# Performance work log

Hardware: AMD Instinct MI355X
Metric: run time of the kernel (lower is better)

## Reference

```python
"""One inference step (DEPTH layers) of a hybrid causal decoder: parallel GLA + dilated sliding-window attention branches merged by per-channel sigmoid gates, ConvFFN channel mixer, DeepNorm post-LayerNorm, Gemma-3n style per-layer input embeddings.

Inputs (in order):
  x_prompt (BATCH, SEQ, D_MODEL), x_sample (DEC_BATCH, DEC_SEQ, D_MODEL)
  p_prompt (DEPTH, BATCH, SEQ, 256), p_sample (DEPTH, DEC_BATCH, DEC_SEQ, 256)
  state_gla (DEPTH, DEC_BATCH, GLA_HEADS, GLA_DK, GLA_DV)   recurrent GLA matrix state
  cache_conv (DEPTH, DEC_BATCH, CONV_W-1, D_FF)              last up-projected rows of the ConvFFN conv branch
  cache_kv_w128 / cache_kv_w512 / cache_kv_w2048 (DEPTH, DEC_BATCH, min(W, PAST_LEN), 2, DIL_HEADS, DIL_HD)
      last min(W, PAST_LEN) rotary keys (index 0) and values (index 1) of each dilated head group, oldest first
  then the weights.
Outputs (tuple):
  y_prompt (BATCH, SEQ, D_MODEL), y_sample (DEC_BATCH, DEC_SEQ, D_MODEL),
  gla_state_prompt (DEPTH, BATCH, H, DK, DV), gla_state_sample (DEPTH, DEC_BATCH, H, DK, DV),
  conv_prompt (DEPTH, BATCH, CONV_W-1, D_FF), conv_sample (DEPTH, DEC_BATCH, CONV_W-1, D_FF),
  kv_w128_prompt, kv_w512_prompt, kv_w2048_prompt (DEPTH, BATCH, min(W, SEQ), 2, DIL_HEADS, DIL_HD),
  kv_w128_sample, kv_w512_sample, kv_w2048_sample (DEPTH, DEC_BATCH, DEC_SEQ, 2, DIL_HEADS, DIL_HD)
      (new rows to append to each window buffer, dropping its oldest DEC_SEQ rows).
"""
import jax, jax.numpy as jnp
from jax import lax
import numpy as np

D_MODEL = 1024
BATCH = 2
SEQ = 8192
DEPTH = 1
DEC_BATCH = 128
DEC_SEQ = 8
PAST_LEN = 8192

GLA_HEADS = 4
GLA_DK = D_MODEL // 2 // GLA_HEADS
GLA_DV = D_MODEL // GLA_HEADS
GLA_QK = GLA_HEADS * GLA_DK
GLA_V = GLA_HEADS * GLA_DV
GLA_RANK = 16
GLA_NORMALIZER = 16.0
GLA_CHUNK = 16
DIL_GROUPS = ((128, 1), (512, 4), (2048, 16))
N_GROUPS = len(DIL_GROUPS)
DIL_HEADS = 8
DIL_HD = 64
DIL_WIDTH = DIL_HEADS * DIL_HD
DIL_QKV = N_GROUPS * DIL_WIDTH
Q_BLOCK = 128
ROPE_THETA = 10000.0
D_FF = (8 * D_MODEL // 3 + 127) // 128 * 128
CONV_W = 3
PLE_DIM = 256
ALPHA = (2.0 * DEPTH) ** 0.25
BETA = (8.0 * DEPTH) ** -0.25
NORM_EPS = 1e-5
IN_SPLITS = (GLA_QK, GLA_QK, GLA_V, GLA_V, GLA_RANK, DIL_QKV, DIL_QKV, DIL_QKV, D_MODEL, D_MODEL)
IN_COLS = sum(IN_SPLITS)
SPLIT_AT = tuple(int(s) for s in np.cumsum(IN_SPLITS)[:-1])


def layer_norm(x, g, b):
    xf = x.astype(jnp.float32)
    mu = jnp.mean(xf, -1, keepdims=True)
    var = jnp.mean(jnp.square(xf - mu), -1, keepdims=True)
    y = (xf - mu) * lax.rsqrt(var + NORM_EPS) * g.astype(jnp.float32) + b.astype(jnp.float32)
    return y.astype(x.dtype)


def rope(x, pos):
    half = x.shape[-1] // 2
    inv = ROPE_THETA ** (-jnp.arange(half, dtype=jnp.float32) / half)
    ang = pos.astype(jnp.float32)[:, None] * inv[None, :]
    cos = jnp.cos(ang)[None, :, None, :]
    sin = jnp.sin(ang)[None, :, None, :]
    xf = x.astype(jnp.float32)
    x1, x2 = xf[..., :half], xf[..., half:]
    return jnp.concatenate([x1 * cos - x2 * sin, x2 * cos + x1 * sin], -1).astype(x.dtype)


def gla_recurrence(q, k, v, logd, s0):
    B, T, H, _ = q.shape
    DV = v.shape[-1]
    C = GLA_CHUNK
    pad = (-T) % C
    n = (T + pad) // C

    def blocks(a):
        a = jnp.pad(a.astype(jnp.float32), ((0, 0), (0, pad), (0, 0), (0, 0)))
        return a.reshape(B, n, C, H, a.shape[-1]).transpose(1, 0, 3, 2, 4)

    qc, kc, vc, gc = blocks(q), blocks(k), blocks(v), blocks(logd)
    causal = jnp.tril(jnp.ones((C, C), bool))

    def step(S, inp):
        qb, kb, vb, gb = inp
        b = jnp.cumsum(gb, axis=2)
        rel = jnp.where(causal[None, None, :, :, None],
                        b[:, :, :, None, :] - b[:, :, None, :, :], -jnp.inf)
        A = jnp.einsum('bhtk,bhsk,bhtsk->bhts', qb, kb, jnp.exp(rel))
        o = jnp.einsum('bhtk,bhkv->bhtv', qb * jnp.exp(b), S) + jnp.einsum('bhts,bhsv->bhtv', A, vb)
        b_last = b[:, :, -1, :]
        S = jnp.exp(b_last)[..., None] * S + jnp.einsum(
            'bhsk,bhsv->bhkv', kb * jnp.exp(b_last[:, :, None, :] - b), vb)
        return S, o

    S, o = lax.scan(step, s0.astype(jnp.float32), (qc, kc, vc, gc))
    o = o.transpose(1, 0, 3, 2, 4).reshape(B, n * C, H, DV)[:, :T]
    return o, S


def dilated_attention(qs, ks, vs, offsets, block):
    B, T, H, hd = qs[0].shape
    nb = T // block
    scale = DIL_HD ** -0.5

    def one_block(bi):
        t0 = bi * block
        outs, lses = [], []
        for (w, r), q, k, v, off in zip(DIL_GROUPS, qs, ks, vs, offsets):
            n_keys = w // r + 1
            qb = lax.dynamic_slice_in_dim(q, t0, block, axis=1).astype(jnp.float32)
            idx = off + t0 + jnp.arange(block)[:, None] - r * jnp.arange(n_keys)[None, :]
            valid = idx >= 0
            idx = jnp.maximum(idx, 0)
            kg = jnp.take(k, idx, axis=1).astype(jnp.float32)
            vg = jnp.take(v, idx, axis=1).astype(jnp.float32)
            s = jnp.einsum('bthd,btnhd->bthn', qb, kg) * scale
            s = jnp.where(valid[None, :, None, :], s, -1e30)
            m = jnp.max(s, -1, keepdims=True)
            pe = jnp.exp(s - m)
            den = jnp.sum(pe, -1)
            outs.append(jnp.einsum('bthn,btnhd->bthd', pe, vg) / den[..., None])
            lses.append(m[..., 0] + jnp.log(den))
        wts = jax.nn.softmax(jnp.stack(lses, 0), axis=0)
        return jnp.sum(wts[..., None] * jnp.stack(outs, 0), axis=0)

    out = lax.map(one_block, jnp.arange(nb))
    return out.transpose(1, 0, 2, 3, 4).reshape(B, T, H, hd)


def conv_ffn(x, conv_prev, w_up, conv_w, conv_b, w_down):
    a, u = jnp.split(x @ w_up, 2, axis=-1)
    T = a.shape[1]
    ext = jnp.concatenate([conv_prev.astype(a.dtype), a], axis=1)
    c = conv_b
    for j in range(CONV_W):
        c = c + conv_w[j] * ext[:, j:j + T]
    y = (jax.nn.gelu(c, approximate=False) * u) @ w_down
    return y, ext[:, T:]


def trunk_layer(x, pe, pos, s0, conv_prev, kv_cache, q_block,
                w_in, w_gk_b, b_gk, gla_norm, w_br_gla, w_br_dil, w_out, ln1_g, ln1_b,
                w_up, conv_w, conv_b, w_down, ln2_g, ln2_b, w_ple_gate, w_ple_proj, ln3_g, ln3_b):
    B, T, _ = x.shape
    h = x @ w_in
    gq, gk, gv, gg, g_lr, dq, dk, dv, gate_a, gate_b = jnp.split(h, SPLIT_AT, axis=-1)

    logd = jax.nn.log_sigmoid((g_lr @ w_gk_b + b_gk).astype(jnp.float32)) / GLA_NORMALIZER
    o, S = gla_recurrence(gq.reshape(B, T, GLA_HEADS, GLA_DK) * (GLA_DK ** -0.5),
                          gk.reshape(B, T, GLA_HEADS, GLA_DK),
                          gv.reshape(B, T, GLA_HEADS, GLA_DV),
                          logd.reshape(B, T, GLA_HEADS, GLA_DK), s0)
    o = o * lax.rsqrt(jnp.mean(jnp.square(o), -1, keepdims=True) + NORM_EPS) * gla_norm.astype(jnp.float32)
    o = o * jax.nn.silu(gg.reshape(B, T, GLA_HEADS, GLA_DV).astype(jnp.float32))
    ya = o.reshape(B, T, GLA_V).astype(x.dtype) @ w_br_gla

    dq = dq.reshape(B, T, N_GROUPS, DIL_HEADS, DIL_HD)
    dk = dk.reshape(B, T, N_GROUPS, DIL_HEADS, DIL_HD)
    dv = dv.reshape(B, T, N_GROUPS, DIL_HEADS, DIL_HD)
    qs = [rope(dq[:, :, g], pos) for g in range(N_GROUPS)]
    ks = [rope(dk[:, :, g], pos) for g in range(N_GROUPS)]
    vs = [dv[:, :, g] for g in range(N_GROUPS)]
    if kv_cache is None:
        keys, vals, offs = ks, vs, [0] * N_GROUPS
        new_kv = [jnp.stack([k, v], 2)[:, -min(w, T):] for (w, _), k, v in zip(DIL_GROUPS, ks, vs)]
    else:
        keys = [jnp.concatenate([c[:, :, 0].astype(k.dtype), k], 1) for c, k in zip(kv_cache, ks)]
        vals = [jnp.concatenate([c[:, :, 1].astype(v.dtype), v], 1) for c, v in zip(kv_cache, vs)]
        offs = [c.shape[1] for c in kv_cache]
        new_kv = [jnp.stack([k, v], 2) for k, v in zip(ks, vs)]
    yb = dilated_attention(qs, keys, vals, offs, q_block)
    yb = yb.reshape(B, T, DIL_WIDTH).astype(x.dtype) @ w_br_dil

    m = jax.nn.sigmoid(gate_a) * ya + jax.nn.sigmoid(gate_b) * yb
    x = layer_norm(ALPHA * x + m @ w_out, ln1_g, ln1_b)

    f, conv_new = conv_ffn(x, conv_prev, w_up, conv_w, conv_b, w_down)
    x = layer_norm(ALPHA * x + f, ln2_g, ln2_b)

    x = layer_norm(ALPHA * x + jax.nn.sigmoid(x @ w_ple_gate) * (pe @ w_ple_proj), ln3_g, ln3_b)
    return x, S.astype(s0.dtype), conv_new, new_kv


def setup_inputs(seed: int = 0) -> dict:
    key = jax.random.key(seed)
    ks = jax.random.split(key, 28)
    f32 = jnp.float32

    def nrm(k, shape, scale=1.0):
        return jax.random.normal(k, shape, f32) * scale

    n_kv = [min(w, PAST_LEN) for w, _ in DIL_GROUPS]
    return {
        'x_prompt': nrm(ks[0], (BATCH, SEQ, D_MODEL)),
        'x_sample': nrm(ks[1], (DEC_BATCH, DEC_SEQ, D_MODEL)),
        'p_prompt': nrm(ks[2], (DEPTH, BATCH, SEQ, PLE_DIM)),
        'p_sample': nrm(ks[3], (DEPTH, DEC_BATCH, DEC_SEQ, PLE_DIM)),
        'state_gla': nrm(ks[4], (DEPTH, DEC_BATCH, GLA_HEADS, GLA_DK, GLA_DV), 0.5),
        'cache_conv': nrm(ks[5], (DEPTH, DEC_BATCH, CONV_W - 1, D_FF)),
        'cache_kv_w128': nrm(ks[6], (DEPTH, DEC_BATCH, n_kv[0], 2, DIL_HEADS, DIL_HD)),
        'cache_kv_w512': nrm(ks[7], (DEPTH, DEC_BATCH, n_kv[1], 2, DIL_HEADS, DIL_HD)),
        'cache_kv_w2048': nrm(ks[8], (DEPTH, DEC_BATCH, n_kv[2], 2, DIL_HEADS, DIL_HD)),
        'w_in': nrm(ks[9], (DEPTH, D_MODEL, IN_COLS), D_MODEL ** -0.5),
        'w_gk_b': nrm(ks[10], (DEPTH, GLA_RANK, GLA_QK), GLA_RANK ** -0.5),
        'b_gk': nrm(ks[11], (DEPTH, GLA_QK), 0.1),
        'gla_norm': 1.0 + nrm(ks[12], (DEPTH, GLA_DV), 0.02),
        'w_br_gla': nrm(ks[13], (DEPTH, GLA_V, D_MODEL), GLA_V ** -0.5),
        'w_br_dil': nrm(ks[14], (DEPTH, DIL_WIDTH, D_MODEL), DIL_WIDTH ** -0.5),
        'w_out': nrm(ks[15], (DEPTH, D_MODEL, D_MODEL), BETA * D_MODEL ** -0.5),
        'ln1_g': 1.0 + nrm(ks[16], (DEPTH, D_MODEL), 0.02),
        'ln1_b': nrm(ks[17], (DEPTH, D_MODEL), 0.02),
        'w_up': nrm(ks[18], (DEPTH, D_MODEL, 2 * D_FF), D_MODEL ** -0.5),
        'conv_w': nrm(ks[19], (DEPTH, CONV_W, D_FF), CONV_W ** -0.5),
        'conv_b': nrm(ks[20], (DEPTH, D_FF), 0.02),
        'w_down': nrm(ks[21], (DEPTH, D_FF, D_MODEL), BETA * D_FF ** -0.5),
        'ln2_g': 1.0 + nrm(ks[22], (DEPTH, D_MODEL), 0.02),
        'ln2_b': nrm(ks[23], (DEPTH, D_MODEL), 0.02),
        'w_ple_gate': nrm(ks[24], (DEPTH, D_MODEL, D_MODEL), D_MODEL ** -0.5),
        'w_ple_proj': nrm(ks[25], (DEPTH, PLE_DIM, D_MODEL), BETA * PLE_DIM ** -0.5),
        'ln3_g': 1.0 + nrm(ks[26], (DEPTH, D_MODEL), 0.02),
        'ln3_b': nrm(ks[27], (DEPTH, D_MODEL), 0.02),
    }


def reference(x_prompt, x_sample, p_prompt, p_sample, state_gla, cache_conv,
              cache_kv_w128, cache_kv_w512, cache_kv_w2048,
              w_in, w_gk_b, b_gk, gla_norm, w_br_gla, w_br_dil, w_out, ln1_g, ln1_b,
              w_up, conv_w, conv_b, w_down, ln2_g, ln2_b, w_ple_gate, w_ple_proj, ln3_g, ln3_b):
    Bp, Tp, _ = x_prompt.shape
    Ts = x_sample.shape[1]
    pos_p = jnp.arange(Tp, dtype=jnp.int32)
    pos_s = PAST_LEN + jnp.arange(Ts, dtype=jnp.int32)
    y_prompt, y_sample = x_prompt, x_sample
    gla_p, gla_s, conv_p, conv_s = [], [], [], []
    kv_p = [[] for _ in range(N_GROUPS)]
    kv_s = [[] for _ in range(N_GROUPS)]
    for i in range(DEPTH):
        lw = (w_in[i], w_gk_b[i], b_gk[i], gla_norm[i], w_br_gla[i], w_br_dil[i], w_out[i],
              ln1_g[i], ln1_b[i], w_up[i], conv_w[i], conv_b[i], w_down[i], ln2_g[i], ln2_b[i],
              w_ple_gate[i], w_ple_proj[i], ln3_g[i], ln3_b[i])
        s0 = jnp.zeros((Bp, GLA_HEADS, GLA_DK, GLA_DV), state_gla.dtype)
        c0 = jnp.zeros((Bp, CONV_W - 1, D_FF), x_prompt.dtype)
        y_prompt, sp, cp, kvp = trunk_layer(y_prompt, p_prompt[i], pos_p, s0, c0, None, Q_BLOCK, *lw)
        y_sample, ss, cs, kvs = trunk_layer(
            y_sample, p_sample[i], pos_s, state_gla[i], cache_conv[i],
            (cache_kv_w128[i], cache_kv_w512[i], cache_kv_w2048[i]), 1, *lw)
        gla_p.append(sp)
        gla_s.append(ss)
        conv_p.append(cp)
        conv_s.append(cs)
        for g in range(N_GROUPS):
            kv_p[g].append(kvp[g])
            kv_s[g].append(kvs[g])
    return (y_prompt, y_sample, jnp.stack(gla_p), jnp.stack(gla_s), jnp.stack(conv_p), jnp.stack(conv_s),
            jnp.stack(kv_p[0]), jnp.stack(kv_p[1]), jnp.stack(kv_p[2]),
            jnp.stack(kv_s[0]), jnp.stack(kv_s[1]), jnp.stack(kv_s[2]))
```

## Files before the change

### kernel.hip

```cpp
#include <hip/hip_runtime.h>
#include <cstdio>
#include <cstdint>
#define GAS __attribute__((address_space(1)))
#define LAS __attribute__((address_space(3)))
namespace pg8 {
#define PG8_LAS __attribute__((address_space(3)))
typedef unsigned short bf16_t;
typedef short bf16x8 __attribute__((ext_vector_type(8)));
typedef float f32x4 __attribute__((ext_vector_type(4)));
typedef unsigned u32x4 __attribute__((ext_vector_type(4)));
constexpr int BM = 256, BK = 64, HALF = 128, HTB = HALF * BK * 2  , STAGE_BYTES = 8 * HTB, NXCD = 8, WGM = 8;

__host__ __device__ __forceinline__ int lds_byte(int r, int c) { const int st = (r >> 4) * 2 + (c >> 5), rr = r & 15, cc = c & 31, ob = rr * 64 + cc * 2; return st * 1024 + (ob ^ (((ob >> 9) & 1) << 5)); }
__host__ __device__ __forceinline__ void stage_rc(int b, int& R, int& C) { const int st = b / 1024, sb = b % 1024, swz = sb ^ (((sb >> 9) & 1) << 5); R = (st >> 1) * 16 + swz / 64; C = (st & 1) * 32 + (swz % 64) / 2; }
__host__ __device__ __forceinline__ int perm32(int rho) { const int n = rho >> 4, i = rho & 15; return 8 * (i >> 2) + 4 * n + (i & 3); }

struct Unit { int pm, pn; };
struct Gemm { const bf16_t* A; const bf16_t* Bt; int M, N, K; };

struct StaticOrder {
    int nM, nN, nwg, G, c;
    __host__ __device__ void init(int M, int N, int G_, int c_) { nM = M / BM; nN = N / BM; nwg = nM * nN; G = G_; c = c_; }
    __host__ __device__ bool next(int i, Unit& u) const {
        const long L = (long)i * G + c; if (L >= nwg) return false;
        int wgid = (int)L; { const int q = nwg / NXCD, r = nwg % NXCD, xcd = wgid % NXCD, off = wgid / NXCD; wgid = (xcd < r ? xcd * (q + 1) : r * (q + 1) + (xcd - r) * q) + off; }
        const int nig = WGM * nN, gid = wgid / nig, fm = gid * WGM, gsz = (nM - fm) < WGM ? (nM - fm) : WGM;
        u.pm = fm + ((wgid % nig) % gsz); u.pn = (wgid % nig) / gsz; return true;
    }
    __device__ __forceinline__ void a_ready(const Unit&) const {}
    __device__ __forceinline__ void done(const Unit&) const {}
};

__device__ __forceinline__ unsigned cvt_pk_bf16(float lo, float hi) { unsigned r; asm volatile("v_cvt_pk_bf16_f32 %0, %1, %2" : "=v"(r) : "v"(lo), "v"(hi)); return r; }
typedef float f32x2 __attribute__((ext_vector_type(2)));
__device__ __forceinline__ f32x2 gelu_pk(f32x2 v) {
    const f32x2 av = __builtin_elementwise_abs(v), d = av * 0.2316418882f + 1.0f;
    f32x2 t; t.x = __builtin_amdgcn_rcpf(d.x); t.y = __builtin_amdgcn_rcpf(d.y);
    f32x2 q = t * 0.5307027145f + (-0.7265760135f); q = q * t + 0.7107068705f; q = q * t + (-0.142248368f); q = q * t + 0.127414796f; q = q * t;
    const f32x2 s = (v * v) * (-0.72134752044f);
    f32x2 e; e.x = __builtin_amdgcn_exp2f(s.x); e.y = __builtin_amdgcn_exp2f(s.y);
    const f32x2 m = v * (q * e), r = v - m;
    f32x2 o; o.x = v.x < 0.f ? m.x : r.x; o.y = v.y < 0.f ? m.y : r.y; return o;
}
template <class Epi, class Sched, bool ALIGN_EPI = false, bool SP2 = false>
__device__ __forceinline__ void gemm_phase(PG8_LAS unsigned char* lds, const Gemm g, const Sched& S, const Epi& E) {
    const int tid = threadIdx.x, wid = __builtin_amdgcn_readfirstlane(tid >> 6), lane = tid & 63, wr = wid >> 2, wc = wid & 3, fr = lane & 15, fq = lane >> 4;
    const int K = g.K, nt = K / BK;
    unsigned voffA[2], voffB[2];
#pragma unroll
    for (int i = 0; i < 2; ++i) { int R, C; stage_rc(tid * 16 + i * 8192, R, C); const int Rb = Epi::PERM ? ((R & ~31) + perm32(R & 31)) : R;
        voffA[i] = (unsigned)(R * K + C) * 2u; voffB[i] = (unsigned)(Rb * K + C) * 2u; }
    const size_t kstep = (size_t)(BK * 2);
    const size_t hstep = (size_t)HALF * K * 2;
    const size_t tstep = 2 * hstep;
    const unsigned ldsw = (unsigned)wid * 1024u;
    const int aoff = lds_byte(wr * 64 + fr, fq * 8), boff = lds_byte(wc * 32 + fr, fq * 8);
#define PG8_SA(b, h) (((b) * 2 + (h)) * HTB)
#define PG8_SB(b, h) ((4 + (b) * 2 + (h)) * HTB)
#define PG8_STAGE(bufoff, gbase, voff) do { _Pragma("unroll") for (int _i = 0; _i < 2; ++_i) \
        __builtin_amdgcn_global_load_lds((const unsigned*)((const char*)(gbase) + (voff)[_i]), (PG8_LAS unsigned*)(lds + (bufoff) + ldsw + _i * 8192), 16, 0, 0); } while (0)
#define PG8_LDA(dst, b, h) do { _Pragma("unroll") for (int m = 0; m < 4; ++m) _Pragma("unroll") for (int k = 0; k < 2; ++k) dst[m][k] = *(const PG8_LAS bf16x8*)(lds + PG8_SA(b, h) + aoff + m * 2048 + k * 1024); } while (0)
#define PG8_LDB(dst, b, h) do { _Pragma("unroll") for (int n = 0; n < 2; ++n) _Pragma("unroll") for (int k = 0; k < 2; ++k) dst[n][k] = *(const PG8_LAS bf16x8*)(lds + PG8_SB(b, h) + boff + n * 2048 + k * 1024); } while (0)
#define PG8_MMA(ai, bj, At, Bt) do { __builtin_amdgcn_s_setprio(1); _Pragma("unroll") for (int m = 0; m < 4; ++m) _Pragma("unroll") for (int n = 0; n < 2; ++n) _Pragma("unroll") for (int k = 0; k < 2; ++k) \
        acc[ai][bj][m][n] = __builtin_amdgcn_mfma_f32_16x16x32_bf16(Bt[n][k], At[m][k], acc[ai][bj][m][n], 0, 0, 0); __builtin_amdgcn_s_setprio(0); } while (0)
#define PG8_WAIT_V(n) asm volatile("s_waitcnt vmcnt(" #n ")" ::: "memory")
#define PG8_WAIT_L(n) asm volatile("s_waitcnt lgkmcnt(" #n ")" ::: "memory")
#define PG8_BAR __builtin_amdgcn_s_barrier()
#define PG8_SCHED __builtin_amdgcn_sched_barrier(0)
    Unit cur, nxt; int ui = 0;
    if (!S.next(0, cur)) return;
    f32x4 acc[2][2][4][2];
#pragma unroll
    for (int a = 0; a < 2; ++a)
#pragma unroll
        for (int b = 0; b < 2; ++b)
#pragma unroll
            for (int m = 0; m < 4; ++m)
#pragma unroll
                for (int n = 0; n < 2; ++n) acc[a][b][m][n] = (f32x4){0.f, 0.f, 0.f, 0.f};
    bf16x8 At[4][2], B0[2][2], B1[2][2];
    const char* cA = (const char*)g.A + (size_t)cur.pm * tstep; const char* cB = (const char*)g.Bt + (size_t)cur.pn * tstep;
    S.a_ready(cur);
    if constexpr (SP2) {
        PG8_STAGE(PG8_SB(0, 0), cB, voffB); PG8_STAGE(PG8_SB(0, 1), cB + hstep, voffB); PG8_STAGE(PG8_SA(0, 0), cA, voffA); PG8_STAGE(PG8_SA(0, 1), cA + hstep, voffA);
        if (wr == 1) PG8_BAR;
        PG8_WAIT_V(2); PG8_BAR;
        PG8_STAGE(PG8_SB(1, 0), cB + kstep, voffB); PG8_STAGE(PG8_SA(1, 0), cA + kstep, voffA); PG8_STAGE(PG8_SB(1, 1), cB + hstep + kstep, voffB);
        PG8_WAIT_V(6); PG8_BAR;
    } else {
        PG8_STAGE(PG8_SB(0, 0), cB, voffB); PG8_STAGE(PG8_SA(0, 0), cA, voffA); PG8_STAGE(PG8_SB(0, 1), cB + hstep, voffB); PG8_STAGE(PG8_SA(0, 1), cA + hstep, voffA);
        if (wr == 1) PG8_BAR;
        PG8_WAIT_V(4); PG8_BAR;
        PG8_STAGE(PG8_SB(1, 0), cB + kstep, voffB); PG8_STAGE(PG8_SA(1, 0), cA + kstep, voffA); PG8_STAGE(PG8_SB(1, 1), cB + hstep + kstep, voffB);
        PG8_WAIT_V(6); PG8_BAR;
    }
    for (;;) {
        const bool has_next = S.next(ui + 1, nxt);
        const char* nA = has_next ? (const char*)g.A + (size_t)nxt.pm * tstep : cA; const char* nB = has_next ? (const char*)g.Bt + (size_t)nxt.pn * tstep : cB;
        for (int t = 0; t < nt; t += 2) {
            const bool last = (t == nt - 2);
            const char* a1 = cA + (size_t)(t + 1) * kstep;
            const char* a2 = last ? nA : cA + (size_t)(t + 2) * kstep; const char* b2 = last ? nB : cB + (size_t)(t + 2) * kstep;
            const char* a3 = a2 + kstep; const char* b3 = b2 + kstep;
            if (last && has_next) S.a_ready(nxt);
            if constexpr (SP2) {
            PG8_LDB(B0, 0, 0); PG8_LDB(B1, 0, 1); PG8_SCHED; PG8_LDA(At, 0, 0); PG8_STAGE(PG8_SA(1, 1), a1 + hstep, voffA);
            PG8_WAIT_V(8); PG8_WAIT_L(0); PG8_BAR; PG8_MMA(0, 0, At, B0); PG8_MMA(0, 1, At, B1); PG8_BAR; PG8_SCHED;
            PG8_LDA(At, 0, 1); PG8_STAGE(PG8_SB(0, 0), b2, voffB); PG8_STAGE(PG8_SB(0, 1), b2 + hstep, voffB); PG8_STAGE(PG8_SA(0, 0), a2, voffA);
            PG8_WAIT_V(8); PG8_WAIT_L(0); PG8_BAR; PG8_MMA(1, 0, At, B0); PG8_MMA(1, 1, At, B1); PG8_BAR; PG8_SCHED;
            PG8_LDB(B0, 1, 0); PG8_LDB(B1, 1, 1); PG8_SCHED; PG8_LDA(At, 1, 0); PG8_STAGE(PG8_SA(0, 1), a2 + hstep, voffA);
            PG8_WAIT_V(8); PG8_WAIT_L(0); PG8_BAR; PG8_MMA(0, 0, At, B0); PG8_MMA(0, 1, At, B1); PG8_BAR; PG8_SCHED;
            PG8_LDA(At, 1, 1); PG8_STAGE(PG8_SB(1, 0), b3, voffB); PG8_STAGE(PG8_SB(1, 1), b3 + hstep, voffB); PG8_STAGE(PG8_SA(1, 0), a3, voffA);
            PG8_WAIT_V(8); PG8_WAIT_L(0); PG8_BAR; PG8_MMA(1, 0, At, B0); PG8_MMA(1, 1, At, B1); PG8_BAR; PG8_SCHED;
            } else {
            PG8_LDB(B0, 0, 0); PG8_SCHED; PG8_LDA(At, 0, 0); PG8_STAGE(PG8_SA(1, 1), a1 + hstep, voffA);
            PG8_WAIT_L(8); PG8_BAR; PG8_WAIT_L(0); PG8_MMA(0, 0, At, B0); PG8_BAR; PG8_SCHED;
            PG8_LDB(B1, 0, 1); PG8_STAGE(PG8_SB(0, 0), b2, voffB);
            PG8_BAR; PG8_WAIT_L(0); PG8_MMA(0, 1, At, B1); PG8_BAR;
            PG8_LDA(At, 0, 1); PG8_STAGE(PG8_SA(0, 0), a2, voffA);
            PG8_BAR; PG8_WAIT_L(0); PG8_MMA(1, 0, At, B0); PG8_BAR; PG8_SCHED;
            PG8_STAGE(PG8_SB(0, 1), b2 + hstep, voffB);
            PG8_WAIT_V(6); PG8_BAR; PG8_MMA(1, 1, At, B1); PG8_BAR;
            PG8_LDB(B0, 1, 0); PG8_SCHED; PG8_LDA(At, 1, 0); PG8_STAGE(PG8_SA(0, 1), a2 + hstep, voffA);
            PG8_WAIT_L(8); PG8_BAR; PG8_WAIT_L(0); PG8_MMA(0, 0, At, B0); PG8_BAR; PG8_SCHED;
            PG8_LDB(B1, 1, 1); PG8_STAGE(PG8_SB(1, 0), b3, voffB);
            PG8_BAR; PG8_WAIT_L(0); PG8_MMA(0, 1, At, B1); PG8_BAR;
            PG8_LDA(At, 1, 1); PG8_STAGE(PG8_SA(1, 0), a3, voffA);
            PG8_BAR; PG8_WAIT_L(0); PG8_MMA(1, 0, At, B0); PG8_BAR; PG8_SCHED;
            PG8_STAGE(PG8_SB(1, 1), b3 + hstep, voffB);
            PG8_WAIT_V(6); PG8_BAR; PG8_MMA(1, 1, At, B1); PG8_BAR;
            }
        }
        if constexpr (ALIGN_EPI) { if (wr == 0) PG8_BAR; }
        if constexpr (!Epi::AFTER_DRAIN) { E(acc, cur, wr, wc, fr, fq); S.done(cur); }
        if (!has_next) break;
#pragma unroll
        for (int a = 0; a < 2; ++a)
#pragma unroll
            for (int b = 0; b < 2; ++b)
#pragma unroll
                for (int m = 0; m < 4; ++m)
#pragma unroll
                    for (int n = 0; n < 2; ++n) acc[a][b][m][n] = (f32x4){0.f, 0.f, 0.f, 0.f};
        cur = nxt; cA = nA; cB = nB; ++ui;
        if constexpr (ALIGN_EPI) { if (wr == 1) PG8_BAR; }
    }
    PG8_WAIT_V(0);
    if constexpr (!ALIGN_EPI) { if (wr == 0) PG8_BAR; }
    PG8_BAR;
    if constexpr (Epi::AFTER_DRAIN) { E.fused(acc, cur, wr, wc, fr, fq, lds, wid, lane); S.done(cur); }
#undef PG8_SA
#undef PG8_SB
#undef PG8_STAGE
#undef PG8_LDA
#undef PG8_LDB
#undef PG8_MMA
#undef PG8_WAIT_V
#undef PG8_WAIT_L
#undef PG8_BAR
#undef PG8_SCHED
}
}
#define RLX_AGENT __ATOMIC_RELAXED, __HIP_MEMORY_SCOPE_AGENT
#define XB_TMO      128
#define XB_XCNT(j)  (256  + 64 * (j))
#define XB_XSUB(j)  (1280 + 64 * (j))
#define XB_XGEN(j)  (2304 + 64 * (j))
#define XB_TOP      3328
#define XB_TOPGEN   3392
#define XCD_BAR_WORDS 3456
#define XB_SPIN_CAP (1u << 18)

__device__ __forceinline__ unsigned xb_ld(unsigned* p)              { return __hip_atomic_load(p, __ATOMIC_RELAXED, __HIP_MEMORY_SCOPE_AGENT); }
__device__ __forceinline__ unsigned xb_add(unsigned* p, unsigned v) { return __hip_atomic_fetch_add(p, v, __ATOMIC_RELAXED, __HIP_MEMORY_SCOPE_AGENT); }
__device__ __forceinline__ unsigned xb_xcc_id() { return (unsigned)__builtin_amdgcn_s_getreg((3 << 11) | 20) & 0xFu; }
#define XB_SPIN(cond, bar) do { unsigned _sp = 0; while (cond) { __builtin_amdgcn_s_sleep(1); \
    if ((++_sp & 255u) == 0u) { if (xb_ld(&(bar)[XB_TMO])) break; if (_sp > XB_SPIN_CAP) { atomicAdd(&(bar)[XB_TMO], 1u); break; } } } } while (0)

struct XcdBarrier {
    unsigned* bar; unsigned x;
    volatile LAS unsigned* st;
};

__device__ __forceinline__ XcdBarrier xcd_barrier_post(unsigned* bar, volatile LAS unsigned* st) {
    XcdBarrier b; b.bar = bar; b.x = xb_xcc_id(); b.st = st;
    if (threadIdx.x == 0) (void)xb_add(&bar[XB_XCNT(b.x)], 1u);
    return b;
}
__device__ __forceinline__ void xcd_barrier_complete(unsigned* bar, unsigned x, unsigned& nloc, unsigned& nx) {
    const unsigned G = gridDim.x * gridDim.y * gridDim.z;
    unsigned sum, cnt, mine, sp = 0u;
    for (;;) {
        sum = 0u; cnt = 0u; mine = 0u;
#pragma unroll
        for (unsigned j = 0; j < 16; ++j) { const unsigned c = xb_ld(&bar[XB_XCNT(j)]); sum += c; cnt += (c > 0u) ? 1u : 0u; mine = (j == x) ? c : mine; }
        if (sum == G) break;
        __builtin_amdgcn_s_sleep(1);
        if ((++sp & 255u) == 0u) { if (xb_ld(&bar[XB_TMO])) break; if (sp > XB_SPIN_CAP) { atomicAdd(&bar[XB_TMO], 1u); break; } }
    }
    nloc = mine > 0u ? mine : 1u; nx = cnt > 0u ? cnt : 1u;
}

__device__ __forceinline__ void xcd_barrier(const XcdBarrier& b) {
    asm volatile("s_waitcnt vmcnt(0)" ::: "memory");
    __syncthreads();
    if (threadIdx.x == 0) {
        unsigned* bar = b.bar;
        __builtin_amdgcn_s_waitcnt(0);
        unsigned nloc = b.st[0], nx = b.st[1];
        if (nloc == 0u) { xcd_barrier_complete(bar, b.x, nloc, nx); b.st[0] = nloc; b.st[1] = nx; }
        const unsigned old = xb_add(&bar[XB_XSUB(b.x)], 1u);
        const unsigned gen = old / nloc;
        if (old + 1u == (gen + 1u) * nloc) {
            __builtin_amdgcn_fence(__ATOMIC_RELEASE, "agent");
            asm volatile("s_waitcnt vmcnt(0)" ::: "memory");
            const unsigned og = xb_add(&bar[XB_TOP], 1u);
            const unsigned tg = og / nx;
            if (og + 1u == (tg + 1u) * nx) xb_add(&bar[XB_TOPGEN], 1u);
            else XB_SPIN(xb_ld(&bar[XB_TOPGEN]) == tg, bar);
            __builtin_amdgcn_fence(__ATOMIC_ACQUIRE, "agent");
            xb_add(&bar[XB_XGEN(b.x)], 1u);
            asm volatile("s_waitcnt vmcnt(0)" ::: "memory");
        } else {
            XB_SPIN(xb_ld(&bar[XB_XGEN(b.x)]) == gen, bar);
            __builtin_amdgcn_fence(__ATOMIC_ACQUIRE, "agent");
            asm volatile("s_waitcnt vmcnt(0)" ::: "memory");
        }
    }
    __syncthreads();
}

typedef unsigned short bf16;
typedef unsigned u32x4 __attribute__((ext_vector_type(4)));
typedef unsigned u32x2 __attribute__((ext_vector_type(2)));
typedef float f32x4 __attribute__((ext_vector_type(4)));
typedef float f32x2 __attribute__((ext_vector_type(2)));
typedef short bf16x8 __attribute__((ext_vector_type(8)));
typedef short v4s __attribute__((ext_vector_type(4)));
typedef __bf16 bf16x2v __attribute__((ext_vector_type(2)));

constexpr int NWAVES = 8, NTHREADS = 512;
constexpr int DM = 1024, MP = 16384, MSMP = 1024, MROWS = 17408, TP = 8192;
constexpr int HLD = 9728;
constexpr int NIN = 9984;
constexpr int C_GQ = 0, C_GK = 512, C_GV = 1024, C_GG = 2048, C_DQ = 3072, C_DK = 4608, C_DV = 6144, C_GA = 7680, C_GB = 8704;
constexpr int FF = 2816;
constexpr float ALPHA = 1.189207115002721f;
constexpr float LN_EPS = 1e-5f;
constexpr float QSCALE_GLA = 0.08838834764831845f;
constexpr float QSCALE_DIL = 0.125f * 1.4426950408889634f;

constexpr size_t MiB = 1u << 20;
constexpr size_t WS_CTL = 0, CTL_ZERO_BYTES = 1 * MiB;
constexpr size_t WS_RCOS = 2 * MiB, WS_RSIN = 4 * MiB;
constexpr size_t WS_BIN = 8 * MiB, WS_BBG = 28 * MiB, WS_BBD = 30 * MiB, WS_BOUT = 31 * MiB, WS_BUP = 33 * MiB, WS_BDN = 44 * MiB, WS_BPG = 50 * MiB, WS_BPP = 52 * MiB;
constexpr size_t WS_XB = 64 * MiB, WS_PEB = 98 * MiB, WS_GLR = 107 * MiB, WS_DC = 109 * MiB, WS_LSE = 110 * MiB;
constexpr size_t WS_H = 128 * MiB, WS_LBUF = 452 * MiB, WS_SBUF = 484 * MiB, WS_OAT = 500 * MiB, WS_OD = 552 * MiB, WS_OG = 570 * MiB;
constexpr size_t WS_T = 604 * MiB, WS_MB = 672 * MiB, WS_R = 706 * MiB, WS_X1 = 774 * MiB, WS_X1B = 842 * MiB, WS_AB = 876 * MiB, WS_HM = 970 * MiB;
constexpr size_t WS_X2 = 1064 * MiB, WS_X2B = 1132 * MiB, WS_PP = 1166 * MiB, WS_END = 1234 * MiB;
static_assert(WS_BIN + (size_t)NIN * DM * 2 <= WS_BBG && WS_H + (size_t)MROWS * HLD * 2 <= WS_LBUF && WS_AB + (size_t)MROWS * FF * 2 <= WS_HM && WS_HM + (size_t)MROWS * FF * 2 <= WS_X2, "ws map");
constexpr int CW_BAR = 4096;

constexpr size_t OFF_Y = 0, OFF_GSP = 17825792, OFF_GSS = 18087936, OFF_CP = 34865152, OFF_CS = 34876416;
constexpr size_t OFF_KVP0 = 35597312, OFF_KVP1 = 35859456, OFF_KVP2 = 36908032, OFF_KVS0 = 41102336, OFF_KVS1 = 42150912, OFF_KVS2 = 43199488, OUT_TOTAL = 44248064;

constexpr int LDS_BYTES = 159744;
constexpr int LDS_MISC = 158720;

__device__ __forceinline__ unsigned pkbf(float lo, float hi) { f32x2 v = {lo, hi}; bf16x2v b = __builtin_convertvector(v, bf16x2v); return __builtin_bit_cast(unsigned, b); }
__device__ __forceinline__ bf16 f2bf(float x) { return (bf16)(pkbf(x, 0.f) & 0xffffu); }
__device__ __forceinline__ float bf2f(bf16 v) { return __uint_as_float((unsigned)v << 16); }
__device__ __forceinline__ float bflo(unsigned w) { return __uint_as_float(w << 16); }
__device__ __forceinline__ float bfhi(unsigned w) { return __uint_as_float(w & 0xffff0000u); }
__device__ __forceinline__ float sigm(float x) { return 1.0f / (1.0f + __expf(-x)); }
__device__ __forceinline__ float logsig16(float z) { return (fminf(z, 0.f) - __logf(1.0f + __expf(-fabsf(z)))) * 0.0625f; }
#define MFMA16(a, b, c) __builtin_amdgcn_mfma_f32_16x16x32_bf16((a), (b), (c), 0, 0, 0)
__device__ __forceinline__ bf16x8 ld_tr(const LAS unsigned char* base, int pitch, int k0, int colbyte0, int lane) {
    const int g = lane >> 4, q = (lane & 15) >> 2, p = lane & 3;
    const LAS unsigned char* a0 = base + (k0 + 8 * g + q) * pitch + colbyte0 + 8 * p;
    const v4s lo = __builtin_amdgcn_ds_read_tr16_b64_v4i16((LAS v4s*)a0);
    const v4s hi = __builtin_amdgcn_ds_read_tr16_b64_v4i16((LAS v4s*)(a0 + 4 * pitch));
    return (bf16x8){lo[0], lo[1], lo[2], lo[3], hi[0], hi[1], hi[2], hi[3]};
}
__device__ __forceinline__ bf16x8 pack8(const f32x4 a, const f32x4 b) {
    u32x4 w; w.x = pkbf(a[0], a[1]); w.y = pkbf(a[2], a[3]); w.z = pkbf(b[0], b[1]); w.w = pkbf(b[2], b[3]); return __builtin_bit_cast(bf16x8, w);
}

namespace pg8 {
struct EpiIn {
    static constexpr bool PERM = true, AFTER_DRAIN = false;
    bf16_t* H; float* GLR; const float* rcos; const float* rsin; float* out;
    __device__ __forceinline__ void operator()(const f32x4 (&acc)[2][2][4][2], const Unit& u, int wr, int wc, int fr, int fq) const {
        const int pn = u.pn;
        const int rowb = u.pm * BM + wr * 64 + fr;
        const int cb = wc * 32 + 8 * fq;
        if (pn == 38) {
            if (cb < 16) {
#pragma unroll
                for (int ai = 0; ai < 2; ++ai)
#pragma unroll
                    for (int m = 0; m < 4; ++m) { float* gp = GLR + (size_t)(rowb + ai * HALF + m * 16) * 16 + cb; *(f32x4*)gp = acc[ai][0][m][0]; *(f32x4*)(gp + 4) = acc[ai][0][m][1]; }
            }
            return;
        }
        const int mode = pn < 2 ? 0 : pn < 8 ? 1 : pn < 12 ? 2 : pn < 18 ? 3 : pn < 24 ? 4 : pn < 30 ? 5 : 6;
        const bool sample = u.pm >= 64;
        const int kvsel = (mode == 5) ? 1 : 0;
        const int pnr = (mode == 5) ? pn - 24 : pn - 18;
        const int g = pnr >> 1;
        const int W = 128 << (2 * g);
        const size_t offs = (g == 0) ? OFF_KVS0 : (g == 1) ? OFF_KVS1 : OFF_KVS2;
        const size_t offp = (g == 0) ? OFF_KVP0 : (g == 1) ? OFF_KVP1 : OFF_KVP2;
#pragma unroll
        for (int ai = 0; ai < 2; ++ai)
#pragma unroll
            for (int m = 0; m < 4; ++m) {
                const int row = rowb + ai * HALF + m * 16;
                bf16_t* hp = H + (size_t)row * HLD + pn * BM + cb;
                const int t = sample ? (row & 7) : (row & 8191);
                const int pos = sample ? 8192 + t : t;
                const int bidx = sample ? ((row - MP) >> 3) : (row >> 13);
                float* kvp = nullptr;
                if (mode == 4 || mode == 5) {
                    if (sample) kvp = out + offs + ((size_t)(bidx * 8 + t) * 2 + kvsel) * 512;
                    else if (t >= 8192 - W) kvp = out + offp + ((size_t)(bidx * W + (t - (8192 - W))) * 2 + kvsel) * 512;
                }
#pragma unroll
                for (int bj = 0; bj < 2; ++bj) {
                    f32x4 v0 = acc[ai][bj][m][0], v1 = acc[ai][bj][m][1];
                    const int cc = bj * HALF + cb;
                    const int hh = (pnr & 1) * 4 + (cc >> 6);
                    if (mode == 0) { v0 = v0 * QSCALE_GLA; v1 = v1 * QSCALE_GLA; }
                    else if (mode == 2) {
#pragma unroll
                        for (int e = 0; e < 4; ++e) { v0[e] = v0[e] * sigm(v0[e]); v1[e] = v1[e] * sigm(v1[e]); }
                    } else if (mode == 6) {
#pragma unroll
                        for (int e = 0; e < 4; ++e) { v0[e] = sigm(v0[e]); v1[e] = sigm(v1[e]); }
                    } else if (mode == 3 || mode == 4) {
                        const int i0 = (cc & 63) >> 1;
                        const f32x4 cs = *(const f32x4*)(rcos + pos * 32 + i0), sn = *(const f32x4*)(rsin + pos * 32 + i0);
                        const f32x4 x1 = {v0[0], v0[2], v1[0], v1[2]}, x2 = {v0[1], v0[3], v1[1], v1[3]};
                        f32x4 y1 = x1 * cs - x2 * sn, y2 = x2 * cs + x1 * sn;
                        if (mode == 4) { if (kvp) { float* o = kvp + hh * 64 + i0; *(f32x4*)o = y1; *(f32x4*)(o + 32) = y2; } }
                        else { y1 = y1 * QSCALE_DIL; y2 = y2 * QSCALE_DIL; }
                        v0 = (f32x4){y1[0], y2[0], y1[1], y2[1]}; v1 = (f32x4){y1[2], y2[2], y1[3], y2[3]};
                    } else if (mode == 5) {
                        if (kvp) { float* o = kvp + hh * 64 + (cc & 63); *(f32x4*)o = v0; *(f32x4*)(o + 4) = v1; }
                    }
                    u32x4 w; w.x = pkbf(v0[0], v0[1]); w.y = pkbf(v0[2], v0[3]); w.z = pkbf(v1[0], v1[1]); w.w = pkbf(v1[2], v1[3]);
                    *(u32x4*)(hp + bj * HALF) = w;
                }
            }
    }
};
struct EpiGateT {
    static constexpr bool PERM = true, AFTER_DRAIN = false;
    const bf16_t* G; int gld; float* T;
    __device__ __forceinline__ void operator()(const f32x4 (&acc)[2][2][4][2], const Unit& u, int wr, int wc, int fr, int fq) const {
        const int rowb = u.pm * BM + wr * 64 + fr, col0 = u.pn * BM + wc * 32 + 8 * fq;
#pragma unroll
        for (int ai = 0; ai < 2; ++ai)
#pragma unroll
            for (int m = 0; m < 4; ++m) { const size_t row = rowb + ai * HALF + m * 16;
#pragma unroll
                for (int bj = 0; bj < 2; ++bj) { const int c = col0 + bj * HALF; const u32x4 gw = *(const u32x4*)(G + row * gld + c);
                    f32x4 v0 = acc[ai][bj][m][0], v1 = acc[ai][bj][m][1];
                    v0 = v0 * (f32x4){bflo(gw.x), bfhi(gw.x), bflo(gw.y), bfhi(gw.y)}; v1 = v1 * (f32x4){bflo(gw.z), bfhi(gw.z), bflo(gw.w), bfhi(gw.w)};
                    float* tp = T + row * DM + c; *(f32x4*)tp = v0; *(f32x4*)(tp + 4) = v1; } }
    }
};
struct EpiGateM {
    static constexpr bool PERM = true, AFTER_DRAIN = false;
    const bf16_t* G; int gld; const float* T; bf16_t* O;
    __device__ __forceinline__ void operator()(const f32x4 (&acc)[2][2][4][2], const Unit& u, int wr, int wc, int fr, int fq) const {
        const int rowb = u.pm * BM + wr * 64 + fr, col0 = u.pn * BM + wc * 32 + 8 * fq;
#pragma unroll
        for (int ai = 0; ai < 2; ++ai)
#pragma unroll
            for (int m = 0; m < 4; ++m) { const size_t row = rowb + ai * HALF + m * 16;
#pragma unroll
                for (int bj = 0; bj < 2; ++bj) { const int c = col0 + bj * HALF; const u32x4 gw = *(const u32x4*)(G + row * gld + c);
                    const float* tp = T + row * DM + c; const f32x4 t0 = *(const f32x4*)tp, t1 = *(const f32x4*)(tp + 4);
                    f32x4 v0 = acc[ai][bj][m][0], v1 = acc[ai][bj][m][1];
                    v0 = t0 + v0 * (f32x4){bflo(gw.x), bfhi(gw.x), bflo(gw.y), bfhi(gw.y)}; v1 = t1 + v1 * (f32x4){bflo(gw.z), bfhi(gw.z), bflo(gw.w), bfhi(gw.w)};
                    u32x4 w; w.x = pkbf(v0[0], v0[1]); w.y = pkbf(v0[2], v0[3]); w.z = pkbf(v1[0], v1[1]); w.w = pkbf(v1[2], v1[3]);
                    *(u32x4*)(O + row * DM + c) = w; } }
    }
};
struct EpiRes {
    static constexpr bool PERM = true, AFTER_DRAIN = false;
    const float* resP; const float* resS; float* R;
    __device__ __forceinline__ void operator()(const f32x4 (&acc)[2][2][4][2], const Unit& u, int wr, int wc, int fr, int fq) const {
        const int rowb = u.pm * BM + wr * 64 + fr, col0 = u.pn * BM + wc * 32 + 8 * fq;
        const float* rb = (u.pm >= 64) ? resS - (size_t)MP * DM : resP;
#pragma unroll
        for (int ai = 0; ai < 2; ++ai)
#pragma unroll
            for (int m = 0; m < 4; ++m) { const size_t row = rowb + ai * HALF + m * 16;
#pragma unroll
                for (int bj = 0; bj < 2; ++bj) { const int c = col0 + bj * HALF; const float* xp = rb + row * DM + c;
                    const f32x4 x0 = *(const f32x4*)xp, x1 = *(const f32x4*)(xp + 4);
                    float* rp = R + row * DM + c; *(f32x4*)rp = x0 * ALPHA + acc[ai][bj][m][0]; *(f32x4*)(rp + 4) = x1 * ALPHA + acc[ai][bj][m][1]; } }
    }
};
struct EpiF32 {
    static constexpr bool PERM = true, AFTER_DRAIN = false;
    float* O;
    __device__ __forceinline__ void operator()(const f32x4 (&acc)[2][2][4][2], const Unit& u, int wr, int wc, int fr, int fq) const {
        const int rowb = u.pm * BM + wr * 64 + fr, col0 = u.pn * BM + wc * 32 + 8 * fq;
#pragma unroll
        for (int ai = 0; ai < 2; ++ai)
#pragma unroll
            for (int m = 0; m < 4; ++m) { const size_t row = rowb + ai * HALF + m * 16;
#pragma unroll
                for (int bj = 0; bj < 2; ++bj) { float* rp = O + row * DM + col0 + bj * HALF; *(f32x4*)rp = acc[ai][bj][m][0]; *(f32x4*)(rp + 4) = acc[ai][bj][m][1]; } }
    }
};
struct EpiPle {
    static constexpr bool PERM = true, AFTER_DRAIN = false;
    const float* X2; const float* PP; float* R;
    __device__ __forceinline__ void operator()(const f32x4 (&acc)[2][2][4][2], const Unit& u, int wr, int wc, int fr, int fq) const {
        const int rowb = u.pm * BM + wr * 64 + fr, col0 = u.pn * BM + wc * 32 + 8 * fq;
#pragma unroll
        for (int ai = 0; ai < 2; ++ai)
#pragma unroll
            for (int m = 0; m < 4; ++m) { const size_t row = rowb + ai * HALF + m * 16;
#pragma unroll
                for (int bj = 0; bj < 2; ++bj) { const size_t o = row * DM + col0 + bj * HALF;
                    const f32x4 x0 = *(const f32x4*)(X2 + o), x1 = *(const f32x4*)(X2 + o + 4), p0 = *(const f32x4*)(PP + o), p1 = *(const f32x4*)(PP + o + 4);
                    f32x4 a0 = acc[ai][bj][m][0], a1 = acc[ai][bj][m][1];
#pragma unroll
                    for (int e = 0; e < 4; ++e) { a0[e] = sigm(a0[e]); a1[e] = sigm(a1[e]); }
                    *(f32x4*)(R + o) = x0 * ALPHA + a0 * p0; *(f32x4*)(R + o + 4) = x1 * ALPHA + a1 * p1; } }
    }
};
struct EpiA {
    static constexpr bool PERM = true, AFTER_DRAIN = false;
    bf16_t* AB; float* out;
    __device__ __forceinline__ void operator()(const f32x4 (&acc)[2][2][4][2], const Unit& u, int wr, int wc, int fr, int fq) const {
        const int rowb = u.pm * BM + wr * 64 + fr, col0 = u.pn * BM + wc * 32 + 8 * fq;
        const bool sample = u.pm >= 64;
#pragma unroll
        for (int ai = 0; ai < 2; ++ai)
#pragma unroll
            for (int m = 0; m < 4; ++m) { const int row = rowb + ai * HALF + m * 16;
                float* cp = nullptr;
                if (sample) { const int t = row & 7; if (t >= 6) cp = out + OFF_CS + ((size_t)((row - MP) >> 3) * 2 + (t - 6)) * FF; }
                else { const int t = row & 8191; if (t >= 8190) cp = out + OFF_CP + ((size_t)(row >> 13) * 2 + (t - 8190)) * FF; }
#pragma unroll
                for (int bj = 0; bj < 2; ++bj) { const int c = col0 + bj * HALF; const f32x4 v0 = acc[ai][bj][m][0], v1 = acc[ai][bj][m][1];
                    if (cp) { *(f32x4*)(cp + c) = v0; *(f32x4*)(cp + c + 4) = v1; }
                    u32x4 w; w.x = pkbf(v0[0], v0[1]); w.y = pkbf(v0[2], v0[3]); w.z = pkbf(v1[0], v1[1]); w.w = pkbf(v1[2], v1[3]);
                    *(u32x4*)(AB + (size_t)row * FF + c) = w; } }
    }
};
struct EpiU {
    static constexpr bool PERM = true, AFTER_DRAIN = false;
    const bf16_t* AB; const float* cprev; const float* cw; const float* cbias; bf16_t* HM;
    __device__ __forceinline__ void ld8(const bf16_t* p, f32x4& a, f32x4& b) const { const u32x4 w = *(const u32x4*)p; a = (f32x4){bflo(w.x), bfhi(w.x), bflo(w.y), bfhi(w.y)}; b = (f32x4){bflo(w.z), bfhi(w.z), bflo(w.w), bfhi(w.w)}; }
    __device__ __forceinline__ void operator()(const f32x4 (&acc)[2][2][4][2], const Unit& u, int wr, int wc, int fr, int fq) const {
        const int rowb = u.pm * BM + wr * 64 + fr, col0 = u.pn * BM + wc * 32 + 8 * fq;
        const bool sample = u.pm >= 64;
#pragma unroll
        for (int bj = 0; bj < 2; ++bj) {
            const int c = col0 + bj * HALF;
            const f32x4 w0a = *(const f32x4*)(cw + c), w0b = *(const f32x4*)(cw + c + 4), w1a = *(const f32x4*)(cw + FF + c), w1b = *(const f32x4*)(cw + FF + c + 4);
            const f32x4 w2a = *(const f32x4*)(cw + 2 * FF + c), w2b = *(const f32x4*)(cw + 2 * FF + c + 4), cba = *(const f32x4*)(cbias + c), cbb = *(const f32x4*)(cbias + c + 4);
#pragma unroll
            for (int ai = 0; ai < 2; ++ai)
#pragma unroll
                for (int m = 0; m < 4; ++m) { const int row = rowb + ai * HALF + m * 16; const int t = sample ? (row & 7) : (row & 8191);
                    f32x4 a0a, a0b, a1a = {0.f, 0.f, 0.f, 0.f}, a1b = a1a, a2a = a1a, a2b = a1a;
                    ld8(AB + (size_t)row * FF + c, a0a, a0b);
                    if (t >= 1) ld8(AB + (size_t)(row - 1) * FF + c, a1a, a1b);
                    else if (sample) { const float* p = cprev + ((size_t)((row - MP) >> 3) * 2 + 1) * FF + c; a1a = *(const f32x4*)p; a1b = *(const f32x4*)(p + 4); }
                    if (t >= 2) ld8(AB + (size_t)(row - 2) * FF + c, a2a, a2b);
                    else if (sample) { const float* p = cprev + ((size_t)((row - MP) >> 3) * 2 + t) * FF + c; a2a = *(const f32x4*)p; a2b = *(const f32x4*)(p + 4); }
                    const f32x4 ca = cba + w0a * a2a + w1a * a1a + w2a * a0a, cbv = cbb + w0b * a2b + w1b * a1b + w2b * a0b;
                    const f32x2 g0 = gelu_pk((f32x2){ca[0], ca[1]}), g1 = gelu_pk((f32x2){ca[2], ca[3]}), g2 = gelu_pk((f32x2){cbv[0], cbv[1]}), g3 = gelu_pk((f32x2){cbv[2], cbv[3]});
                    const f32x4 u0 = acc[ai][bj][m][0], u1 = acc[ai][bj][m][1];
                    u32x4 w; w.x = pkbf(g0.x * u0[0], g0.y * u0[1]); w.y = pkbf(g1.x * u0[2], g1.y * u0[3]); w.z = pkbf(g2.x * u1[0], g2.y * u1[1]); w.w = pkbf(g3.x * u1[2], g3.y * u1[3]);
                    *(u32x4*)(HM + (size_t)row * FF + c) = w; }
        }
    }
};
}

__device__ const float kRopeInv[32] = {
    1.000000000e+00f, 7.498942614e-01f, 5.623413324e-01f, 4.216965139e-01f, 3.162277639e-01f, 2.371373773e-01f, 1.778279394e-01f, 1.333521307e-01f,
    1.000000015e-01f, 7.498941571e-02f, 5.623413250e-02f, 4.216965288e-02f, 3.162277490e-02f, 2.371373773e-02f, 1.778279431e-02f, 1.333521493e-02f,
    9.999999776e-03f, 7.498941850e-03f, 5.623413250e-03f, 4.216964822e-03f, 3.162277630e-03f, 2.371373586e-03f, 1.778279431e-03f, 1.333521446e-03f,
    1.000000047e-03f, 7.498942432e-04f, 5.623413017e-04f, 4.216965172e-04f, 3.162277571e-04f, 2.371373703e-04f, 1.778279402e-04f, 1.333521504e-04f};

__device__ __forceinline__ int win_dst(int ns) {
    if (ns < 3072) return ns;
    if (ns < 3088) return 9728 + (ns - 3072);
    const int c = ns - 16;
    if (c < 6144) { const int hb = c & ~63, d = c & 63; return hb + 2 * (d & 31) + (d >> 5); }
    return c;
}
template <bool MAPIN>
__device__ __forceinline__ void transpose_item(const float* W, int K, int N, bf16* WT, LAS float* scr, int item, int lane) {
    const int nblk = (N + 31) / 32, kb = item / nblk, nb = item % nblk, k0 = 64 * kb, n0 = 32 * nb;
    const bool okr = (n0 + (lane & 31)) < N;
#pragma unroll 8
    for (int i = 0; i < 32; ++i) { const int kk = 2 * i + (lane >> 5); scr[kk * 33 + (lane & 31)] = okr ? W[(size_t)(k0 + kk) * N + n0 + (lane & 31)] : 0.f; }
    asm volatile("s_waitcnt lgkmcnt(0)" ::: "memory");
    const int c = lane & 7;
#pragma unroll
    for (int j = 0; j < 4; ++j) { const int n = (lane >> 3) + 8 * j; const LAS float* s = scr + (8 * c) * 33 + n;
        u32x4 o; o.x = pkbf(s[0 * 33], s[1 * 33]); o.y = pkbf(s[2 * 33], s[3 * 33]); o.z = pkbf(s[4 * 33], s[5 * 33]); o.w = pkbf(s[6 * 33], s[7 * 33]);
        const int ns = n0 + n;
        if (ns < N) { const int dr = MAPIN ? win_dst(ns) : ns; *(u32x4*)(WT + (size_t)dr * K + k0 + 8 * c) = o; } }
    asm volatile("s_waitcnt lgkmcnt(0)" ::: "memory");
}
__device__ __forceinline__ void row_to_bf16(const float* src, bf16* dst, int ncol, int lane) {
    for (int c = lane * 4; c < ncol; c += 256) { const f32x4 v = *(const f32x4*)(src + c); u32x2 w; w.x = pkbf(v[0], v[1]); w.y = pkbf(v[2], v[3]); *(u32x2*)(dst + c) = w; }
}
__device__ __forceinline__ void ln_pass(const float* R, const float* gam, const float* bet, float* of32, bf16* obf, int gw, int ngw, int lane) {
    f32x4 gv[4], bv[4];
#pragma unroll
    for (int j = 0; j < 4; ++j) { gv[j] = *(const f32x4*)(gam + 4 * lane + 256 * j); bv[j] = *(const f32x4*)(bet + 4 * lane + 256 * j); }
    for (int row = gw; row < MROWS; row += ngw) {
        const float* xr = R + (size_t)row * DM + 4 * lane;
        f32x4 v[4]; float s = 0.f;
#pragma unroll
        for (int j = 0; j < 4; ++j) { v[j] = *(const f32x4*)(xr + 256 * j); s += (v[j][0] + v[j][1]) + (v[j][2] + v[j][3]); }
#pragma unroll
        for (int o = 1; o < 64; o <<= 1) s += __shfl_xor(s, o);
        const float mean = s * (1.f / DM); float s2 = 0.f;
#pragma unroll
        for (int j = 0; j < 4; ++j) { v[j] = v[j] - mean; s2 += (v[j][0] * v[j][0] + v[j][1] * v[j][1]) + (v[j][2] * v[j][2] + v[j][3] * v[j][3]); }
#pragma unroll
        for (int o = 1; o < 64; o <<= 1) s2 += __shfl_xor(s2, o);
        const float rstd = 1.0f / sqrtf(s2 * (1.f / DM) + LN_EPS);
#pragma unroll
        for (int j = 0; j < 4; ++j) { const f32x4 y = v[j] * rstd * gv[j] + bv[j];
            if (of32) *(f32x4*)(of32 + (size_t)row * DM + 4 * lane + 256 * j) = y;
            if (obf) { u32x2 w; w.x = pkbf(y[0], y[1]); w.y = pkbf(y[2], y[3]); *(u32x2*)(obf + (size_t)row * DM + 4 * lane + 256 * j) = w; } }
    }
}

constexpr int AT_PITCH = 144, AT_VOFF = 272 * 144;
__device__ __forceinline__ void attn_softmax(f32x4 (&sc)[5][2], int kbase, int kq, int klo, int khi, int g4, bf16x8 (&pf)[5], float& lsum, float& mx) {
    float m = -INFINITY;
#pragma unroll
    for (int ks = 0; ks < 5; ++ks)
#pragma unroll
        for (int be = 0; be < 2; ++be)
#pragma unroll
            for (int i = 0; i < 4; ++i) { const int key = kbase + 32 * ks + 8 * g4 + 4 * be + i; const bool ok = (key <= kq) && (key + 128 >= kq) && (key >= klo) && (key < khi);
                const float s = ok ? sc[ks][be][i] : -INFINITY; sc[ks][be][i] = s; m = fmaxf(m, s); }
    m = fmaxf(m, __shfl_xor(m, 16)); m = fmaxf(m, __shfl_xor(m, 32));
    float l = 0.f;
#pragma unroll
    for (int ks = 0; ks < 5; ++ks) {
#pragma unroll
        for (int be = 0; be < 2; ++be)
#pragma unroll
            for (int i = 0; i < 4; ++i) { const float p = __builtin_amdgcn_exp2f(sc[ks][be][i] - m); sc[ks][be][i] = p; l += p; }
        pf[ks] = pack8(sc[ks][0], sc[ks][1]);
    }
    l += __shfl_xor(l, 16); l += __shfl_xor(l, 32);
    lsum = l; mx = m;
}

__device__ __forceinline__ void attn_prompt_unit(LAS unsigned char* lds, int unit, const bf16* H, bf16* OAT, float* LSE, int tid, int lane, int wid) {
    const int g = unit >> 10, rem = unit & 1023, b = rem >> 9, rem2 = rem & 511, h = rem2 >> 6, x = rem2 & 63;
    const int sh = 2 * g, r = 1 << sh;
    const int nqb = 64 >> sh;
    const int c = x / nqb, qb = x % nqb;
    const int rowbase = b * TP;
    const int jk0 = 128 * qb - 128;
    const int colk = C_DK + g * 512 + h * 64, colv = C_DV + g * 512 + h * 64, colq = C_DQ + g * 512 + h * 64;
#pragma unroll
    for (int i = 0; i < 8; ++i) {
        const int p = tid + 512 * i, kv = p >> 11, rr = (p & 2047) >> 3, pc = p & 7;
        const int jk = jk0 + rr;
        u32x4 val = {0u, 0u, 0u, 0u};
        if (jk >= 0) val = *(const u32x4*)(H + (size_t)(rowbase + jk * r + c) * HLD + (kv ? colv : colk) + pc * 8);
        *(LAS u32x4*)(lds + (kv ? AT_VOFF : 0) + rr * AT_PITCH + pc * 16) = val;
    }
    if (tid < 256) { const int kv = tid >> 7, rr = 256 + ((tid & 127) >> 3), pc = tid & 7; *(LAS u32x4*)(lds + (kv ? AT_VOFF : 0) + rr * AT_PITCH + pc * 16) = (u32x4){0u, 0u, 0u, 0u}; }
    __syncthreads();
    {
        const int fr = lane & 15, g4 = lane >> 4;
        const int jq = 128 * qb + 16 * wid + fr;
        const size_t qrow = (size_t)(rowbase + jq * r + c);
        const bf16* qp = H + qrow * HLD + colq + 8 * g4;
        const bf16x8 qf0 = *(const bf16x8*)qp, qf1 = *(const bf16x8*)(qp + 32);
        f32x4 sc[5][2];
#pragma unroll
        for (int ks = 0; ks < 5; ++ks)
#pragma unroll
            for (int be = 0; be < 2; ++be) {
                const int krow = 16 * wid + 32 * ks + 8 * (fr >> 2) + 4 * be + (fr & 3);
                const LAS unsigned char* kp = lds + krow * AT_PITCH + 16 * g4;
                const bf16x8 k0 = *(const LAS bf16x8*)kp, k1 = *(const LAS bf16x8*)(kp + 64);
                f32x4 a = {0.f, 0.f, 0.f, 0.f}; a = MFMA16(k0, qf0, a); a = MFMA16(k1, qf1, a); sc[ks][be] = a;
            }
        bf16x8 pf[5]; float l, mx;
        attn_softmax(sc, 16 * wid, 128 + 16 * wid + fr, (qb == 0) ? 128 : 0, 256, g4, pf, l, mx);
        f32x4 oT[4];
#pragma unroll
        for (int db = 0; db < 4; ++db) { oT[db] = (f32x4){0.f, 0.f, 0.f, 0.f};
#pragma unroll
            for (int ks = 0; ks < 5; ++ks) { const bf16x8 vf = ld_tr(lds + AT_VOFF, AT_PITCH, 16 * wid + 32 * ks, 32 * db, lane); oT[db] = MFMA16(vf, pf[ks], oT[db]); } }
        const float il = 1.0f / l;
        bf16* op = OAT + ((size_t)g * MROWS + qrow) * 512 + h * 64 + 4 * g4;
#pragma unroll
        for (int db = 0; db < 4; ++db) { u32x2 w; w.x = pkbf(oT[db][0] * il, oT[db][1] * il); w.y = pkbf(oT[db][2] * il, oT[db][3] * il); *(u32x2*)(op + 16 * db) = w; }
        if (g4 == 0) LSE[((size_t)g * MROWS + qrow) * 8 + h] = mx + __log2f(l);
    }
    __syncthreads();
}

__device__ __forceinline__ void attn_dec_unit(LAS unsigned char* lds, int unit, const float* ck0, const float* ck1, const float* ck2, const bf16* H, bf16* OAT, float* LSE, int lane, int wid) {
    int g, b, c;
    if (unit < 128) { g = 0; b = unit; c = 0; } else if (unit < 640) { g = 1; b = (unit - 128) >> 2; c = (unit - 128) & 3; } else { g = 2; b = (unit - 640) >> 3; c = (unit - 640) & 7; }
    const int sh = 2 * g, r = 1 << sh, W = 128 << sh, nnew = 8 >> (g == 0 ? 0 : g == 1 ? 2 : 3);
    const int h = wid, fr = lane & 15, g4 = lane >> 4;
    const float* cache = ((g == 0) ? ck0 : (g == 1) ? ck1 : ck2) + (size_t)b * W * 1024 + h * 64;
    const size_t nrow0 = (size_t)MP + 8 * b;
    const int colk = C_DK + g * 512 + h * 64, colv = C_DV + g * 512 + h * 64, colq = C_DQ + g * 512 + h * 64;
    LAS unsigned char* wl = lds + wid * (32 * AT_PITCH);
    const int qi = fr < nnew ? fr : nnew - 1;
    const bf16* qp = H + (nrow0 + c + r * qi) * HLD + colq + 8 * g4;
    const bf16x8 qf0 = *(const bf16x8*)qp, qf1 = *(const bf16x8*)(qp + 32);
    f32x4 sc[5][2];
#pragma unroll
    for (int ks = 0; ks < 4; ++ks)
#pragma unroll
        for (int be = 0; be < 2; ++be) {
            const int key = 32 * ks + 8 * (fr >> 2) + 4 * be + (fr & 3);
            const float* kp = cache + (size_t)(c + r * key) * 1024 + 4 * g4;
            const f32x4 lo0 = *(const f32x4*)kp, hi0 = *(const f32x4*)(kp + 32), lo1 = *(const f32x4*)(kp + 16), hi1 = *(const f32x4*)(kp + 48);
            u32x4 w0, w1;
            w0.x = pkbf(lo0[0], hi0[0]); w0.y = pkbf(lo0[1], hi0[1]); w0.z = pkbf(lo0[2], hi0[2]); w0.w = pkbf(lo0[3], hi0[3]);
            w1.x = pkbf(lo1[0], hi1[0]); w1.y = pkbf(lo1[1], hi1[1]); w1.z = pkbf(lo1[2], hi1[2]); w1.w = pkbf(lo1[3], hi1[3]);
            f32x4 a = {0.f, 0.f, 0.f, 0.f}; a = MFMA16(__builtin_bit_cast(bf16x8, w0), qf0, a); a = MFMA16(__builtin_bit_cast(bf16x8, w1), qf1, a); sc[ks][be] = a;
        }
#pragma unroll
    for (int be = 0; be < 2; ++be) {
        const int i = 8 * (fr >> 2) + 4 * be + (fr & 3);
        bf16x8 k0 = {0, 0, 0, 0, 0, 0, 0, 0}, k1 = k0;
        if (i < nnew) { const bf16* kp = H + (nrow0 + c + r * i) * HLD + colk + 8 * g4; k0 = *(const bf16x8*)kp; k1 = *(const bf16x8*)(kp + 32); }
        f32x4 a = {0.f, 0.f, 0.f, 0.f}; a = MFMA16(k0, qf0, a); a = MFMA16(k1, qf1, a); sc[4][be] = a;
    }
    bf16x8 pf[5]; float l, mx;
    attn_softmax(sc, 0, 128 + fr, 0, 128 + nnew, g4, pf, l, mx);
    f32x4 oT[4];
#pragma unroll
    for (int db = 0; db < 4; ++db) oT[db] = (f32x4){0.f, 0.f, 0.f, 0.f};
#pragma unroll
    for (int ks = 0; ks < 5; ++ks) {
        if (ks < 4) {
#pragma unroll
            for (int i = 0; i < 8; ++i) { const int rr = 4 * i + g4; const f32x4 v = *(const f32x4*)(cache + (size_t)(c + r * (32 * ks + rr)) * 1024 + 512 + 4 * fr);
                u32x2 w; w.x = pkbf(v[0], v[1]); w.y = pkbf(v[2], v[3]); *(LAS u32x2*)(wl + rr * AT_PITCH + fr * 8) = w; }
        } else {
#pragma unroll
            for (int i = 0; i < 4; ++i) { const int rr = 8 * i + (lane >> 3), pc = lane & 7; u32x4 val = {0u, 0u, 0u, 0u};
                if (rr < nnew) val = *(const u32x4*)(H + (nrow0 + c + r * rr) * HLD + colv + pc * 8);
                *(LAS u32x4*)(wl + rr * AT_PITCH + pc * 16) = val; }
        }
#pragma unroll
        for (int db = 0; db < 4; ++db) { const bf16x8 vf = ld_tr(wl, AT_PITCH, 0, 32 * db, lane); oT[db] = MFMA16(vf, pf[ks], oT[db]); }
    }
    if (fr < nnew) {
        const float il = 1.0f / l;
        const size_t qrow = nrow0 + c + r * fr;
        bf16* op = OAT + ((size_t)g * MROWS + qrow) * 512 + h * 64 + 4 * g4;
#pragma unroll
        for (int db = 0; db < 4; ++db) { u32x2 w; w.x = pkbf(oT[db][0] * il, oT[db][1] * il); w.y = pkbf(oT[db][2] * il, oT[db][3] * il); *(u32x2*)(op + 16 * db) = w; }
        if (g4 == 0) LSE[((size_t)g * MROWS + qrow) * 8 + h] = mx + __log2f(l);
    }
}

constexpr int G1_GLR = 0, G1_PART = 4096, G1_DEC = 6144, G1_K = 8192, G1_KP = 272, G1_V = 8192 + 64 * 272, G1_VP = 528;
__device__ __forceinline__ void g1_unit(LAS unsigned char* lds, int unit, const bf16* H, const float* GLR, const float* wgk, const float* bgk, float* LBUF, float* DC, int tid, int lane, int wid) {
    const int bh = unit >> 5, cch = unit & 31, b = bh >> 2, h = bh & 3;
    const int row0 = b * TP + cch * 256;
    const int ch = tid & 127, sq = tid >> 7;
    float w[16];
#pragma unroll
    for (int r = 0; r < 16; ++r) w[r] = wgk[r * 512 + h * 128 + ch];
    const float bias = bgk[h * 128 + ch];
    f32x4 acc[2][8];
#pragma unroll
    for (int vb = 0; vb < 2; ++vb)
#pragma unroll
        for (int kb = 0; kb < 8; ++kb) acc[vb][kb] = (f32x4){0.f, 0.f, 0.f, 0.f};
    float btot = 0.f;
    for (int j = 0; j < 4; ++j) {
        const int rj = row0 + 64 * j;
        if (tid < 256) *(LAS f32x4*)(lds + G1_GLR + tid * 16) = *(const f32x4*)(GLR + (size_t)rj * 16 + tid * 4);
#pragma unroll
        for (int i = 0; i < 4; ++i) { const int p = tid + 512 * i, rr = p >> 5, pc = p & 31;
            *(LAS u32x4*)(lds + G1_V + rr * G1_VP + pc * 16) = *(const u32x4*)(H + (size_t)(rj + rr) * HLD + C_GV + h * 256 + pc * 8); }
        __syncthreads();
        float ld[16]; float loc = 0.f;
#pragma unroll
        for (int i = 0; i < 16; ++i) {
            const LAS f32x4* gp = (const LAS f32x4*)(lds + G1_GLR + (16 * sq + i) * 64);
            const f32x4 a0 = gp[0], a1 = gp[1], a2 = gp[2], a3 = gp[3];
            float z = bias;
#pragma unroll
            for (int e = 0; e < 4; ++e) { z += a0[e] * w[e]; z += a1[e] * w[4 + e]; z += a2[e] * w[8 + e]; z += a3[e] * w[12 + e]; }
            ld[i] = logsig16(z); loc += ld[i];
        }
        *(LAS float*)(lds + G1_PART + (sq * 128 + ch) * 4) = loc;
        __syncthreads();
        const float p0 = *(const LAS float*)(lds + G1_PART + ch * 4), p1 = *(const LAS float*)(lds + G1_PART + (128 + ch) * 4);
        const float p2 = *(const LAS float*)(lds + G1_PART + (256 + ch) * 4), p3 = *(const LAS float*)(lds + G1_PART + (384 + ch) * 4);
        const float tot = (p0 + p1) + (p2 + p3);
        float bb = (sq > 0 ? p0 : 0.f) + (sq > 1 ? p1 : 0.f) + (sq > 2 ? p2 : 0.f);
#pragma unroll
        for (int i = 0; i < 16; ++i) {
            bb += ld[i];
            const float kv = bf2f(H[(size_t)(rj + 16 * sq + i) * HLD + C_GK + h * 128 + ch]);
            *(LAS bf16*)(lds + G1_K + (16 * sq + i) * G1_KP + ch * 2) = f2bf(kv * __expf(tot - bb));
        }
        if (sq == 0) *(LAS float*)(lds + G1_DEC + ch * 4) = __expf(tot);
        btot += tot;
        __syncthreads();
        if (j > 0) {
#pragma unroll
            for (int kb = 0; kb < 8; ++kb) { const float d = *(const LAS float*)(lds + G1_DEC + (16 * kb + (lane & 15)) * 4);
#pragma unroll
                for (int vb = 0; vb < 2; ++vb) acc[vb][kb] = acc[vb][kb] * d; }
        }
#pragma unroll
        for (int s2 = 0; s2 < 2; ++s2) {
            bf16x8 af[2];
#pragma unroll
            for (int vb = 0; vb < 2; ++vb) af[vb] = ld_tr(lds + G1_V, G1_VP, 32 * s2, (32 * wid + 16 * vb) * 2, lane);
#pragma unroll
            for (int kb = 0; kb < 8; ++kb) { const bf16x8 bfr = ld_tr(lds + G1_K, G1_KP, 32 * s2, 32 * kb, lane);
#pragma unroll
                for (int vb = 0; vb < 2; ++vb) acc[vb][kb] = MFMA16(af[vb], bfr, acc[vb][kb]); }
        }
        __syncthreads();
    }
    float* lb = LBUF + (size_t)unit * 256 * 128;
#pragma unroll
    for (int vb = 0; vb < 2; ++vb)
#pragma unroll
        for (int kb = 0; kb < 8; ++kb)
#pragma unroll
            for (int i = 0; i < 4; ++i) lb[(size_t)(32 * wid + 16 * vb + 4 * (lane >> 4) + i) * 128 + 16 * kb + (lane & 15)] = acc[vb][kb][i];
    if (sq == 0) DC[unit * 128 + ch] = __expf(btot);
}

constexpr int GS_COEF = 0, GS_QB = 12288, GS_KB = 16384, GS_A = 20480, GS_VV = 20736, GS_OP = 28928, GS_RED = 45312;
__device__ __forceinline__ void gla_sample_unit(LAS unsigned char* lds, int unit, const bf16* H, const float* GLR, const float* wgk, const float* bgk, const float* state, const float* gnorm,
                                                float* out, bf16* OG, int tid, int lane, int wid) {
    const int b = unit >> 2, h = unit & 3;
    const size_t row0 = (size_t)MP + 8 * b;
    LAS float* coef = (LAS float*)(lds + GS_COEF);
    LAS float* qb = (LAS float*)(lds + GS_QB);
    LAS float* kb = (LAS float*)(lds + GS_KB);
    LAS float* Am = (LAS float*)(lds + GS_A);
    LAS float* vv = (LAS float*)(lds + GS_VV);
    LAS float* op = (LAS float*)(lds + GS_OP);
    LAS float* red = (LAS float*)(lds + GS_RED);
    if (tid < 128) {
        const int ch = tid;
        float bt[8]; float bc = 0.f;
        const float bias = bgk[h * 128 + ch];
        float w[16];
#pragma unroll
        for (int r = 0; r < 16; ++r) w[r] = wgk[r * 512 + h * 128 + ch];
#pragma unroll
        for (int t = 0; t < 8; ++t) { const float* gp = GLR + (row0 + t) * 16; float z = bias;
#pragma unroll
            for (int r = 0; r < 16; ++r) z += gp[r] * w[r];
            bc += logsig16(z); bt[t] = bc; }
#pragma unroll
        for (int t = 0; t < 8; ++t) {
            const float qv = bf2f(H[(row0 + t) * HLD + C_GQ + h * 128 + ch]), kv = bf2f(H[(row0 + t) * HLD + C_GK + h * 128 + ch]);
            const float e = __expf(bt[t]);
            coef[ch * 24 + t] = qv * e; coef[ch * 24 + 8 + t] = kv * __expf(bt[7] - bt[t]);
            qb[t * 128 + ch] = qv * e; kb[t * 128 + ch] = kv * __expf(-bt[t]);
        }
        coef[ch * 24 + 16] = __expf(bt[7]);
    }
#pragma unroll
    for (int i = 0; i < 4; ++i) { const int idx = tid + 512 * i, s = idx >> 8, v = idx & 255; vv[idx] = bf2f(H[(row0 + s) * HLD + C_GV + h * 256 + v]); }
    __syncthreads();
    if (tid < 64) { const int t = tid >> 3, s = tid & 7; float a = 0.f;
        if (s <= t) for (int k = 0; k < 128; ++k) a += qb[t * 128 + k] * kb[s * 128 + k];
        Am[tid] = a; }
    {
        const int v = tid & 255, kh = tid >> 8;
        float o[8], vs[8];
#pragma unroll
        for (int t = 0; t < 8; ++t) { o[t] = 0.f; vs[t] = vv[t * 256 + v]; }
        const float* S0 = state + ((size_t)(b * 4 + h) * 128) * 256 + v;
        float* S1 = out + OFF_GSS + ((size_t)(b * 4 + h) * 128) * 256 + v;
#pragma unroll 4
        for (int kk = 0; kk < 64; ++kk) {
            const int k = kh * 64 + kk;
            const float s0 = S0[(size_t)k * 256];
            const LAS f32x4* cp = (const LAS f32x4*)(coef + k * 24);
            const f32x4 c0 = cp[0], c1 = cp[1], c2 = cp[2], c3 = cp[3]; const float d7 = coef[k * 24 + 16];
            o[0] += c0[0] * s0; o[1] += c0[1] * s0; o[2] += c0[2] * s0; o[3] += c0[3] * s0; o[4] += c1[0] * s0; o[5] += c1[1] * s0; o[6] += c1[2] * s0; o[7] += c1[3] * s0;
            float sn = d7 * s0;
            sn += c2[0] * vs[0]; sn += c2[1] * vs[1]; sn += c2[2] * vs[2]; sn += c2[3] * vs[3]; sn += c3[0] * vs[4]; sn += c3[1] * vs[5]; sn += c3[2] * vs[6]; sn += c3[3] * vs[7];
            S1[(size_t)k * 256] = sn;
        }
#pragma unroll
        for (int t = 0; t < 8; ++t) op[(kh * 8 + t) * 256 + v] = o[t];
    }
    __syncthreads();
    float o[8];
    {
        const int v = tid & 255;
#pragma unroll
        for (int t = 0; t < 8; ++t) { float a = op[t * 256 + v] + op[(8 + t) * 256 + v];
#pragma unroll
            for (int s = 0; s < 8; ++s) if (s <= t) a += Am[t * 8 + s] * vv[s * 256 + v];
            o[t] = a; }
        if (tid < 256) {
#pragma unroll
            for (int t = 0; t < 8; ++t) { float q = o[t] * o[t];
#pragma unroll
                for (int of = 1; of < 64; of <<= 1) q += __shfl_xor(q, of);
                if (lane == 0) red[wid * 8 + t] = q; }
        }
    }
    __syncthreads();
    if (tid < 256) {
        const int v = tid;
        const float gn = gnorm[v];
#pragma unroll
        for (int t = 0; t < 8; ++t) {
            const float ss = (red[t] + red[8 + t]) + (red[16 + t] + red[24 + t]);
            const float rs = 1.0f / sqrtf(ss * (1.f / 256.f) + LN_EPS);
            const float gg = bf2f(H[(row0 + t) * HLD + C_GG + h * 256 + v]);
            OG[(row0 + t) * DM + h * 256 + v] = f2bf(o[t] * rs * gn * gg);
        }
    }
    __syncthreads();
}

constexpr int G3_R0 = 0, G3_R1 = 69632, G3_P = 272, G3_GLR = 139264, G3_PART = 155648, G3_VP = 528;
__device__ __forceinline__ void g3_unit(LAS unsigned char* lds, int unit, const bf16* H, const float* GLR, const float* wgk, const float* bgk, const bf16* SBUF, const float* gnorm, bf16* OG,
                                        int tid, int lane, int wid) {
    const int bh = unit >> 5, cch = unit & 31, b = bh >> 2, h = bh & 3;
    const int row0 = b * TP + cch * 256;
    const int ch = tid & 127, qt = tid >> 7;
#pragma unroll
    for (int i = 0; i < 2; ++i) { const int idx = tid + 512 * i; *(LAS f32x4*)(lds + G3_GLR + idx * 16) = *(const f32x4*)(GLR + (size_t)row0 * 16 + idx * 4); }
    float w[16];
#pragma unroll
    for (int r = 0; r < 16; ++r) w[r] = wgk[r * 512 + h * 128 + ch];
    const float bias = bgk[h * 128 + ch];
    __syncthreads();
    float loc = 0.f;
#pragma unroll 4
    for (int i = 0; i < 64; ++i) {
        const LAS f32x4* gp = (const LAS f32x4*)(lds + G3_GLR + (64 * qt + i) * 64);
        const f32x4 a0 = gp[0], a1 = gp[1], a2 = gp[2], a3 = gp[3];
        float z = bias;
#pragma unroll
        for (int e = 0; e < 4; ++e) { z += a0[e] * w[e]; z += a1[e] * w[4 + e]; z += a2[e] * w[8 + e]; z += a3[e] * w[12 + e]; }
        loc += logsig16(z);
    }
    *(LAS float*)(lds + G3_PART + (qt * 128 + ch) * 4) = loc;
    __syncthreads();
    {
        const float p0 = *(const LAS float*)(lds + G3_PART + ch * 4), p1 = *(const LAS float*)(lds + G3_PART + (128 + ch) * 4), p2 = *(const LAS float*)(lds + G3_PART + (256 + ch) * 4);
        float bb = (qt > 0 ? p0 : 0.f) + (qt > 1 ? p1 : 0.f) + (qt > 2 ? p2 : 0.f);
#pragma unroll 4
        for (int i = 0; i < 64; ++i) {
            const LAS f32x4* gp = (const LAS f32x4*)(lds + G3_GLR + (64 * qt + i) * 64);
            const f32x4 a0 = gp[0], a1 = gp[1], a2 = gp[2], a3 = gp[3];
            float z = bias;
#pragma unroll
            for (int e = 0; e < 4; ++e) { z += a0[e] * w[e]; z += a1[e] * w[4 + e]; z += a2[e] * w[8 + e]; z += a3[e] * w[12 + e]; }
            bb += logsig16(z);
            const size_t rr = (size_t)(row0 + 64 * qt + i) * HLD + h * 128 + ch;
            const float qv = bf2f(H[rr + C_GQ]), kv = bf2f(H[rr + C_GK]);
            *(LAS bf16*)(lds + G3_R0 + (64 * qt + i) * G3_P + ch * 2) = f2bf(qv * __expf(bb));
            *(LAS bf16*)(lds + G3_R1 + (64 * qt + i) * G3_P + ch * 2) = f2bf(kv * __expf(-bb));
        }
    }
    __syncthreads();
    const int fr = lane & 15, g4 = lane >> 4;
    const int tb0 = wid, tb1 = 15 - wid;
    bf16x8 qf[2][4];
#pragma unroll
    for (int ks = 0; ks < 4; ++ks) {
        qf[0][ks] = *(const LAS bf16x8*)(lds + G3_R0 + (16 * tb0 + fr) * G3_P + (32 * ks + 8 * g4) * 2);
        qf[1][ks] = *(const LAS bf16x8*)(lds + G3_R0 + (16 * tb1 + fr) * G3_P + (32 * ks + 8 * g4) * 2);
    }
    __syncthreads();
#pragma unroll 1
    for (int x = 0; x < 2; ++x) {
        const int tb = x ? tb1 : tb0;
#pragma unroll
        for (int i = 0; i < 8; ++i) { const int p = tid + 512 * i, rr = p >> 4, pc = p & 15;
            *(LAS u32x4*)(lds + G3_R0 + rr * G3_P + pc * 16) = *(const u32x4*)(SBUF + ((size_t)unit * 256 + rr) * 128 + pc * 8); }
        __syncthreads();
        bf16x8 qx[4];
#pragma unroll
        for (int ks = 0; ks < 4; ++ks) qx[ks] = x ? qf[1][ks] : qf[0][ks];
        f32x4 oT[16];
#pragma unroll
        for (int vb = 0; vb < 16; ++vb) oT[vb] = (f32x4){0.f, 0.f, 0.f, 0.f};
#pragma unroll
        for (int vb = 0; vb < 16; ++vb)
#pragma unroll
            for (int ks = 0; ks < 4; ++ks) { const bf16x8 sf = *(const LAS bf16x8*)(lds + G3_R0 + (16 * vb + fr) * G3_P + (32 * ks + 8 * g4) * 2);
                oT[vb] = MFMA16(sf, qx[ks], oT[vb]); }
        __syncthreads();
        const int jmax = x ? 3 : 1;
#pragma unroll 1
        for (int j = 0; j <= jmax; ++j) {
#pragma unroll
            for (int i = 0; i < 4; ++i) { const int p = tid + 512 * i, rr = p >> 5, pc = p & 31;
                *(LAS u32x4*)(lds + G3_R0 + rr * G3_VP + pc * 16) = *(const u32x4*)(H + (size_t)(row0 + 64 * j + rr) * HLD + C_GV + h * 256 + pc * 8); }
            __syncthreads();
            if ((tb >> 2) >= j) {
#pragma unroll
                for (int ks2 = 0; ks2 < 2; ++ks2) {
                    f32x4 aT[2];
#pragma unroll
                    for (int be = 0; be < 2; ++be) {
                        aT[be] = (f32x4){0.f, 0.f, 0.f, 0.f};
                        const int srow = 64 * j + 32 * ks2 + 8 * (fr >> 2) + 4 * be + (fr & 3);
#pragma unroll
                        for (int ks = 0; ks < 4; ++ks) { const bf16x8 kf = *(const LAS bf16x8*)(lds + G3_R1 + srow * G3_P + (32 * ks + 8 * g4) * 2); aT[be] = MFMA16(kf, qx[ks], aT[be]); }
                    }
                    if ((tb >> 2) == j) {
#pragma unroll
                        for (int be = 0; be < 2; ++be)
#pragma unroll
                            for (int i = 0; i < 4; ++i) if (32 * ks2 + 8 * g4 + 4 * be + i > 16 * (tb & 3) + fr) aT[be][i] = 0.f;
                    }
                    const bf16x8 pfx = pack8(aT[0], aT[1]);
#pragma unroll
                    for (int vb = 0; vb < 16; ++vb) { const bf16x8 vf = ld_tr(lds + G3_R0, G3_VP, 32 * ks2, 32 * vb, lane); oT[vb] = MFMA16(vf, pfx, oT[vb]); }
                }
            }
            __syncthreads();
        }
        {
            const int t = 16 * tb + fr; const size_t row = (size_t)row0 + t;
            float ss = 0.f;
#pragma unroll
            for (int vb = 0; vb < 16; ++vb)
#pragma unroll
                for (int i = 0; i < 4; ++i) ss += oT[vb][i] * oT[vb][i];
            ss += __shfl_xor(ss, 16); ss += __shfl_xor(ss, 32);
            const float rs = 1.0f / sqrtf(ss * (1.f / 256.f) + LN_EPS);
#pragma unroll
            for (int vb = 0; vb < 16; ++vb) { const int v = 16 * vb + 4 * g4; const f32x4 gn = *(const f32x4*)(gnorm + v);
                const u32x2 gw = *(const u32x2*)(H + row * HLD + C_GG + h * 256 + v);
                const f32x4 o = oT[vb] * rs * gn * (f32x4){bflo(gw.x), bfhi(gw.x), bflo(gw.y), bfhi(gw.y)};
                u32x2 wv; wv.x = pkbf(o[0], o[1]); wv.y = pkbf(o[2], o[3]); *(u32x2*)(OG + row * DM + h * 256 + v) = wv; }
        }
    }
}

constexpr int LDS_TAB = LDS_MISC + 16;
template <class T> __device__ __forceinline__ T* ldp(const LAS unsigned char* lds, int i) {
    const LAS unsigned* t = (const LAS unsigned*)(lds + LDS_TAB) + 2 * i;
    const unsigned lo = __builtin_amdgcn_readfirstlane(t[0]), hi = __builtin_amdgcn_readfirstlane(t[1]);
    return (T*)(GAS T*)(((unsigned long long)hi << 32) | lo);
}
struct Args { const float* in[28]; float* outp; unsigned char* wsp; int ph_lo, ph_hi; };
constexpr int N_PHASES = 14;
#define x_prompt (ldp<const float>(lds, 0))
#define x_sample (ldp<const float>(lds, 1))
#define p_prompt (ldp<const float>(lds, 2))
#define p_sample (ldp<const float>(lds, 3))
#define state_gla (ldp<const float>(lds, 4))
#define cache_conv (ldp<const float>(lds, 5))
#define ck0 (ldp<const float>(lds, 6))
#define ck1 (ldp<const float>(lds, 7))
#define ck2 (ldp<const float>(lds, 8))
#define w_in (ldp<const float>(lds, 9))
#define w_gk_b (ldp<const float>(lds, 10))
#define b_gk (ldp<const float>(lds, 11))
#define gla_norm (ldp<const float>(lds, 12))
#define w_br_gla (ldp<const float>(lds, 13))
#define w_br_dil (ldp<const float>(lds, 14))
#define w_out (ldp<const float>(lds, 15))
#define ln1_g (ldp<const float>(lds, 16))
#define ln1_b (ldp<const float>(lds, 17))
#define w_up (ldp<const float>(lds, 18))
#define conv_w (ldp<const float>(lds, 19))
#define conv_b (ldp<const float>(lds, 20))
#define w_down (ldp<const float>(lds, 21))
#define ln2_g (ldp<const float>(lds, 22))
#define ln2_b (ldp<const float>(lds, 23))
#define w_ple_gate (ldp<const float>(lds, 24))
#define w_ple_proj (ldp<const float>(lds, 25))
#define ln3_g (ldp<const float>(lds, 26))
#define ln3_b (ldp<const float>(lds, 27))
#define RCOS ((float*)(ldp<unsigned char>(lds, 29) + WS_RCOS))
#define RSIN ((float*)(ldp<unsigned char>(lds, 29) + WS_RSIN))
#define BIN ((bf16*)(ldp<unsigned char>(lds, 29) + WS_BIN))
#define BBG ((bf16*)(ldp<unsigned char>(lds, 29) + WS_BBG))
#define BBD ((bf16*)(ldp<unsigned char>(lds, 29) + WS_BBD))
#define BOUT ((bf16*)(ldp<unsigned char>(lds, 29) + WS_BOUT))
#define BUP ((bf16*)(ldp<unsigned char>(lds, 29) + WS_BUP))
#define BDN ((bf16*)(ldp<unsigned char>(lds, 29) + WS_BDN))
#define BPG ((bf16*)(ldp<unsigned char>(lds, 29) + WS_BPG))
#define BPP ((bf16*)(ldp<unsigned char>(lds, 29) + WS_BPP))
#define XB ((bf16*)(ldp<unsigned char>(lds, 29) + WS_XB))
#define PEB ((bf16*)(ldp<unsigned char>(lds, 29) + WS_PEB))
#define GLR ((float*)(ldp<unsigned char>(lds, 29) + WS_GLR))
#define DC ((float*)(ldp<unsigned char>(lds, 29) + WS_DC))
#define LSE ((float*)(ldp<unsigned char>(lds, 29) + WS_LSE))
#define H ((bf16*)(ldp<unsigned char>(lds, 29) + WS_H))
#define LBUF ((float*)(ldp<unsigned char>(lds, 29) + WS_LBUF))
#define SBUF ((bf16*)(ldp<unsigned char>(lds, 29) + WS_SBUF))
#define OAT ((bf16*)(ldp<unsigned char>(lds, 29) + WS_OAT))
#define OD ((bf16*)(ldp<unsigned char>(lds, 29) + WS_OD))
#define OG ((bf16*)(ldp<unsigned char>(lds, 29) + WS_OG))
#define T ((float*)(ldp<unsigned char>(lds, 29) + WS_T))
#define MB ((bf16*)(ldp<unsigned char>(lds, 29) + WS_MB))
#define R ((float*)(ldp<unsigned char>(lds, 29) + WS_R))
#define X1 ((float*)(ldp<unsigned char>(lds, 29) + WS_X1))
#define X1B ((bf16*)(ldp<unsigned char>(lds, 29) + WS_X1B))
#define AB ((bf16*)(ldp<unsigned char>(lds, 29) + WS_AB))
#define HM ((bf16*)(ldp<unsigned char>(lds, 29) + WS_HM))
#define X2 ((float*)(ldp<unsigned char>(lds, 29) + WS_X2))
#define X2B ((bf16*)(ldp<unsigned char>(lds, 29) + WS_X2B))
#define PP ((float*)(ldp<unsigned char>(lds, 29) + WS_PP))
#define out (ldp<float>(lds, 28))

__global__ void __launch_bounds__(NTHREADS, 2) mk_fwd(Args args) {
    extern __shared__ __attribute__((aligned(16))) unsigned char lds_raw[];
    LAS unsigned char* lds = (LAS unsigned char*)lds_raw;
    const int tid = threadIdx.x, lane = tid & 63, wid = __builtin_amdgcn_readfirstlane(tid >> 6);
    const int G = gridDim.x, bx = blockIdx.x;
    const int gw = bx * NWAVES + wid, NGW = G * NWAVES;
    const int gt = bx * NTHREADS + tid, NGT = G * NTHREADS;
    if (tid < 4) ((LAS unsigned*)(lds + LDS_MISC))[tid] = 0u;
    if (tid == 0) {
        LAS unsigned long long* tab = (LAS unsigned long long*)(lds + LDS_TAB);
#pragma unroll
        for (int i = 0; i < 28; ++i) tab[i] = (unsigned long long)args.in[i];
        tab[28] = (unsigned long long)args.outp; tab[29] = (unsigned long long)args.wsp;
    }
    __syncthreads();
    unsigned* ctl = (unsigned*)(ldp<unsigned char>(lds, 29) + WS_CTL);
    const int lo = args.ph_lo, hi = args.ph_hi;
    const bool multi = (hi - lo) > 1;
    XcdBarrier bar; bar.bar = ctl + CW_BAR; bar.x = 0; bar.st = nullptr;
    if (multi) bar = xcd_barrier_post(ctl + CW_BAR, (volatile LAS unsigned*)(lds + LDS_MISC));
#ifndef PHMASK
#define PHMASK 0xffffffffu
#endif
#define IN(k) (((PHMASK >> (k)) & 1u) && lo <= (k) && (k) < hi)
#define SEAM(k) do { if (IN(k) && IN((k) + 1)) xcd_barrier(bar); } while (0)

    if (IN(0)) {
        LAS float* scr = (LAS float*)(lds + wid * 16384);
        constexpr int I_IN = 16 * 305, I_BG = 16 * 32, I_BD = 8 * 32, I_OUT = 16 * 32, I_UP = 16 * 176, I_DN = 44 * 32, I_PG = 16 * 32, I_PP = 4 * 32;
        constexpr int NITEMS = I_IN + I_BG + I_BD + I_OUT + I_UP + I_DN + I_PG + I_PP;
        for (int it = gw; it < NITEMS; it += NGW) {
            int r = it;
            if (r < I_IN) { transpose_item<true>(w_in, 1024, 9744, BIN, scr, r, lane); continue; } r -= I_IN;
            if (r < I_BG) { transpose_item<false>(w_br_gla, 1024, 1024, BBG, scr, r, lane); continue; } r -= I_BG;
            if (r < I_BD) { transpose_item<false>(w_br_dil, 512, 1024, BBD, scr, r, lane); continue; } r -= I_BD;
            if (r < I_OUT) { transpose_item<false>(w_out, 1024, 1024, BOUT, scr, r, lane); continue; } r -= I_OUT;
            if (r < I_UP) { transpose_item<false>(w_up, 1024, 5632, BUP, scr, r, lane); continue; } r -= I_UP;
            if (r < I_DN) { transpose_item<false>(w_down, 2816, 1024, BDN, scr, r, lane); continue; } r -= I_DN;
            if (r < I_PG) { transpose_item<false>(w_ple_gate, 1024, 1024, BPG, scr, r, lane); continue; } r -= I_PG;
            transpose_item<false>(w_ple_proj, 256, 1024, BPP, scr, r, lane);
        }
        for (int i = gt; i < 240 * 128; i += NGT) *(u32x4*)(BIN + (size_t)9744 * 1024 + (size_t)i * 8) = (u32x4){0u, 0u, 0u, 0u};
        for (int m = gw; m < MROWS; m += NGW) {
            const float* xs = (m < MP) ? x_prompt + (size_t)m * DM : x_sample + (size_t)(m - MP) * DM;
            row_to_bf16(xs, XB + (size_t)m * DM, DM, lane);
            const float* ps = (m < MP) ? p_prompt + (size_t)m * 256 : p_sample + (size_t)(m - MP) * 256;
            row_to_bf16(ps, PEB + (size_t)m * 256, 256, lane);
        }
        for (int idx = gt; idx < 8200 * 32; idx += NGT) {
            const int pos = idx >> 5, i = idx & 31;
            const float a32 = (float)pos * kRopeInv[i];
            const double a = (double)a32;
            const double n = rint(a * 0.15915494309189535);
            double rr = fma(-n, 6.283185307179586, a); rr = fma(-n, 2.4492935982947064e-16, rr);
            const double r2 = rr * rr;
            double sp = -1.0 / 25852016738884976640000.0;
            sp = sp * r2 + 1.0 / 51090942171709440000.0;
            sp = sp * r2 - 1.0 / 121645100408832000.0;
            sp = sp * r2 + 1.0 / 355687428096000.0;
            sp = sp * r2 - 1.0 / 1307674368000.0;
            sp = sp * r2 + 1.0 / 6227020800.0;
            sp = sp * r2 - 1.0 / 39916800.0;
            sp = sp * r2 + 1.0 / 362880.0;
            sp = sp * r2 - 1.0 / 5040.0;
            sp = sp * r2 + 1.0 / 120.0;
            sp = sp * r2 - 1.0 / 6.0;
            sp = sp * r2 + 1.0;
            double cp = 1.0 / 620448401733239439360000.0;
            cp = cp * r2 - 1.0 / 1124000727777607680000.0;
            cp = cp * r2 + 1.0 / 2432902008176640000.0;
            cp = cp * r2 - 1.0 / 6402373705728000.0;
            cp = cp * r2 + 1.0 / 20922789888000.0;
            cp = cp * r2 - 1.0 / 87178291200.0;
            cp = cp * r2 + 1.0 / 479001600.0;
            cp = cp * r2 - 1.0 / 3628800.0;
            cp = cp * r2 + 1.0 / 40320.0;
            cp = cp * r2 - 1.0 / 720.0;
            cp = cp * r2 + 1.0 / 24.0;
            cp = cp * r2 - 0.5;
            cp = cp * r2 + 1.0;
            RCOS[idx] = (float)cp; RSIN[idx] = (float)(sp * rr);
        }
    }
    SEAM(0);

    if (IN(1)) {
        pg8::Gemm g{XB, BIN, MROWS, NIN, DM}; pg8::StaticOrder S; S.init(MROWS, NIN, G, bx);
        pg8::EpiIn E{H, GLR, RCOS, RSIN, out};
        pg8::gemm_phase<pg8::EpiIn, pg8::StaticOrder, true, true>(lds, g, S, E);
    }
    SEAM(1);

    if (IN(2)) {
        const bool dec_first = (bx & 1) != 0;
        if (dec_first) { for (int u = bx; u < 1664; u += G) attn_dec_unit(lds, u, ck0, ck1, ck2, H, OAT, LSE, lane, wid); __syncthreads(); }
        for (int u = bx; u < 256; u += G) g1_unit(lds, u, H, GLR, w_gk_b, b_gk, LBUF, DC, tid, lane, wid);
        __syncthreads();
        for (int u = bx; u < 512; u += G) gla_sample_unit(lds, u, H, GLR, w_gk_b, b_gk, state_gla, gla_norm, out, OG, tid, lane, wid);
        __syncthreads();
        for (int u = bx; u < 3072; u += G) attn_prompt_unit(lds, u, H, OAT, LSE, tid, lane, wid);
        __syncthreads();
        if (!dec_first) { for (int u = bx; u < 1664; u += G) attn_dec_unit(lds, u, ck0, ck1, ck2, H, OAT, LSE, lane, wid); }
    }
    SEAM(2);

    if (IN(3)) {
        for (int e = gt; e < 8 * 32768; e += NGT) {
            const int bh = e >> 15, idx = e & 32767, v = idx >> 7, k = idx & 127;
            float s = 0.f;
#pragma unroll 1
            for (int c0 = 0; c0 < 32; c0 += 8) {
                float lv[8], dv[8];
#pragma unroll
                for (int c = 0; c < 8; ++c) { const int unit = bh * 32 + c0 + c; lv[c] = LBUF[(size_t)unit * 32768 + idx]; dv[c] = DC[unit * 128 + k]; }
#pragma unroll
                for (int c = 0; c < 8; ++c) { const int unit = bh * 32 + c0 + c; SBUF[(size_t)unit * 32768 + idx] = f2bf(s); s = dv[c] * s + lv[c]; }
            }
            out[OFF_GSP + ((size_t)bh * 128 + k) * 256 + v] = s;
        }
        for (int e = gt; e < MROWS * 64; e += NGT) {
            const int row = e >> 6, pc = e & 63, hh = pc >> 3;
            const float l0 = LSE[((size_t)0 * MROWS + row) * 8 + hh], l1 = LSE[((size_t)1 * MROWS + row) * 8 + hh], l2 = LSE[((size_t)2 * MROWS + row) * 8 + hh];
            const float mx = fmaxf(l0, fmaxf(l1, l2));
            float w0 = __builtin_amdgcn_exp2f(l0 - mx), w1 = __builtin_amdgcn_exp2f(l1 - mx), w2 = __builtin_amdgcn_exp2f(l2 - mx);
            const float inv = 1.0f / (w0 + w1 + w2); w0 *= inv; w1 *= inv; w2 *= inv;
            const u32x4 a = *(const u32x4*)(OAT + ((size_t)0 * MROWS + row) * 512 + pc * 8), bq = *(const u32x4*)(OAT + ((size_t)1 * MROWS + row) * 512 + pc * 8), cq = *(const u32x4*)(OAT + ((size_t)2 * MROWS + row) * 512 + pc * 8);
            u32x4 o;
            o.x = pkbf(w0 * bflo(a.x) + w1 * bflo(bq.x) + w2 * bflo(cq.x), w0 * bfhi(a.x) + w1 * bfhi(bq.x) + w2 * bfhi(cq.x));
            o.y = pkbf(w0 * bflo(a.y) + w1 * bflo(bq.y) + w2 * bflo(cq.y), w0 * bfhi(a.y) + w1 * bfhi(bq.y) + w2 * bfhi(cq.y));
            o.z = pkbf(w0 * bflo(a.z) + w1 * bflo(bq.z) + w2 * bflo(cq.z), w0 * bfhi(a.z) + w1 * bfhi(bq.z) + w2 * bfhi(cq.z));
            o.w = pkbf(w0 * bflo(a.w) + w1 * bflo(bq.w) + w2 * bflo(cq.w), w0 * bfhi(a.w) + w1 * bfhi(bq.w) + w2 * bfhi(cq.w));
            *(u32x4*)(OD + (size_t)row * 512 + pc * 8) = o;
        }
    }
    SEAM(3);

    if (IN(4)) {
        for (int u = bx; u < 256; u += G) { g3_unit(lds, u, H, GLR, w_gk_b, b_gk, SBUF, gla_norm, OG, tid, lane, wid); __syncthreads(); }
    }
    SEAM(4);

    if (IN(5)) {
        { pg8::Gemm g{OG, BBG, MROWS, DM, DM}; pg8::StaticOrder S; S.init(MROWS, DM, G, bx); pg8::EpiGateT E{H + C_GA, HLD, T};
          pg8::gemm_phase<pg8::EpiGateT, pg8::StaticOrder, true, true>(lds, g, S, E); }
        __syncthreads();
        { pg8::Gemm g{OD, BBD, MROWS, DM, 512}; pg8::StaticOrder S; S.init(MROWS, DM, G, bx); pg8::EpiGateM E{H + C_GB, HLD, T, MB};
          pg8::gemm_phase<pg8::EpiGateM, pg8::StaticOrder, true, true>(lds, g, S, E); }
    }
    SEAM(5);

    if (IN(6)) {
        { pg8::Gemm g{MB, BOUT, MROWS, DM, DM}; pg8::StaticOrder S; S.init(MROWS, DM, G, bx); pg8::EpiRes E{x_prompt, x_sample, R};
          pg8::gemm_phase<pg8::EpiRes, pg8::StaticOrder, true, true>(lds, g, S, E); }
        __syncthreads();
        { pg8::Gemm g{PEB, BPP, MROWS, DM, 256}; pg8::StaticOrder S; S.init(MROWS, DM, G, bx); pg8::EpiF32 E{PP};
          pg8::gemm_phase<pg8::EpiF32, pg8::StaticOrder, true, true>(lds, g, S, E); }
    }
    SEAM(6);
    if (IN(7)) ln_pass(R, ln1_g, ln1_b, X1, X1B, gw, NGW, lane);
    SEAM(7);
    if (IN(8)) {
        pg8::Gemm g{X1B, BUP, MROWS, FF, DM}; pg8::StaticOrder S; S.init(MROWS, FF, G, bx); pg8::EpiA E{AB, out};
        pg8::gemm_phase<pg8::EpiA, pg8::StaticOrder, true, true>(lds, g, S, E);
    }
    SEAM(8);
    if (IN(9)) {
        pg8::Gemm g{X1B, BUP + (size_t)FF * DM, MROWS, FF, DM}; pg8::StaticOrder S; S.init(MROWS, FF, G, bx); pg8::EpiU E{AB, cache_conv, conv_w, conv_b, HM};
        pg8::gemm_phase<pg8::EpiU, pg8::StaticOrder, true, true>(lds, g, S, E);
    }
    SEAM(9);
    if (IN(10)) {
        pg8::Gemm g{HM, BDN, MROWS, DM, FF}; pg8::StaticOrder S; S.init(MROWS, DM, G, bx); pg8::EpiRes E{X1, X1 + (size_t)MP * DM, R};
        pg8::gemm_phase<pg8::EpiRes, pg8::StaticOrder, true, true>(lds, g, S, E);
    }
    SEAM(10);
    if (IN(11)) ln_pass(R, ln2_g, ln2_b, X2, X2B, gw, NGW, lane);
    SEAM(11);
    if (IN(12)) {
        pg8::Gemm g{X2B, BPG, MROWS, DM, DM}; pg8::StaticOrder S; S.init(MROWS, DM, G, bx); pg8::EpiPle E{X2, PP, R};
        pg8::gemm_phase<pg8::EpiPle, pg8::StaticOrder, true, true>(lds, g, S, E);
    }
    SEAM(12);
    if (IN(13)) ln_pass(R, ln3_g, ln3_b, out + OFF_Y, nullptr, gw, NGW, lane);
#undef IN
#undef SEAM
}

#undef x_prompt
#undef x_sample
#undef p_prompt
#undef p_sample
#undef state_gla
#undef cache_conv
#undef ck0
#undef ck1
#undef ck2
#undef w_in
#undef w_gk_b
#undef b_gk
#undef gla_norm
#undef w_br_gla
#undef w_br_dil
#undef w_out
#undef ln1_g
#undef ln1_b
#undef w_up
#undef conv_w
#undef conv_b
#undef w_down
#undef ln2_g
#undef ln2_b
#undef w_ple_gate
#undef w_ple_proj
#undef ln3_g
#undef ln3_b
#undef RCOS
#undef RSIN
#undef BIN
#undef BBG
#undef BBD
#undef BOUT
#undef BUP
#undef BDN
#undef BPG
#undef BPP
#undef XB
#undef PEB
#undef GLR
#undef DC
#undef LSE
#undef H
#undef LBUF
#undef SBUF
#undef OAT
#undef OD
#undef OG
#undef T
#undef MB
#undef R
#undef X1
#undef X1B
#undef AB
#undef HM
#undef X2
#undef X2B
#undef PP
#undef out
#ifndef MK_N_LAUNCHES
#define MK_N_LAUNCHES 1
#endif
extern "C" void kernel_launch(void* const* d_in, const int* in_sizes, int n_in, void* d_out, int out_size, void* d_ws, size_t ws_size, hipStream_t stream) {
    static int grid = 0;
    if (grid == 0) {
        if (n_in != 28 || out_size != (int)OUT_TOTAL || ws_size < WS_END) { fprintf(stderr, "kernel_launch: unexpected sizes (n_in %d, out %d, ws %zu)\n", n_in, out_size, ws_size); grid = -1; return; }
        int dev = 0, cus = 0, per_cu = 0;
        if (hipGetDevice(&dev) != hipSuccess || hipDeviceGetAttribute(&cus, hipDeviceAttributeMultiprocessorCount, dev) != hipSuccess) { grid = -1; return; }
        if (hipFuncSetAttribute((const void*)mk_fwd, hipFuncAttributeMaxDynamicSharedMemorySize, LDS_BYTES) != hipSuccess) { fprintf(stderr, "kernel_launch: hipFuncSetAttribute failed\n"); grid = -1; return; }
        if (hipOccupancyMaxActiveBlocksPerMultiprocessor(&per_cu, (const void*)mk_fwd, NTHREADS, LDS_BYTES) != hipSuccess || per_cu < 1) { fprintf(stderr, "kernel_launch: occupancy query says %d\n", per_cu); }
        (void)hipGetLastError();
        grid = cus;
    }
    if (grid < 0) return;
    (void)hipMemsetAsync((char*)d_ws + WS_CTL, 0, CTL_ZERO_BYTES, stream);
    Args a{};
    for (int i = 0; i < 28; ++i) a.in[i] = (const float*)d_in[i];
    a.outp = (float*)d_out; a.wsp = (unsigned char*)d_ws;
    if (MK_N_LAUNCHES == 1) { a.ph_lo = 0; a.ph_hi = N_PHASES; hipLaunchKernelGGL(mk_fwd, dim3(grid), dim3(NTHREADS), LDS_BYTES, stream, a); }
    else { for (int p = 0; p < N_PHASES; ++p) { a.ph_lo = p; a.ph_hi = p + 1; hipLaunchKernelGGL(mk_fwd, dim3(grid), dim3(NTHREADS), LDS_BYTES, stream, a); } }
}
```

Baseline: 1.824 ms.

## Fold decode-batch rows into prompt GEMM tiles via extra 16-row slab

Adds a new GEMM driver that processes the prompt M tiles and, alongside each, a 16-row slab of the decode-sample rows as extra MFMA work. This avoids padding the small sample batch into its own 256-row tiles, cutting wasted compute and tile scheduling. Epilogues are refactored into per-element functors. The attention prompt loop is also switched to a phase function. Risks include extra LDS usage, added register pressure, and subtle indexing errors in the sample slab mapping. Debug repeat and duplicate-launch macros are added but default to off.

```diff
diff --git a/kernel.hip b/kernel.hip
--- a/kernel.hip
+++ b/kernel.hip
@@ -161,6 +161,125 @@
 #undef PG8_SCHED
 }
 }
+
+namespace pg8 {
+constexpr int XS_OFF = STAGE_BYTES, STAGE_BYTES_X = STAGE_BYTES + 4096;
+struct GemmX { const bf16_t* A; const bf16_t* AX; const bf16_t* Bt; int N, K; };
+struct OrderX {
+    int nN, nwg, G, c;
+    __host__ __device__ void init(int N, int G_, int c_) { nN = N / BM; nwg = 64 * nN; G = G_; c = c_; }
+    __host__ __device__ bool next(int i, Unit& u) const {
+        const long L = (long)i * G + c; if (L >= nwg) return false;
+        int wgid = (int)L; { const int q = nwg / NXCD, r = nwg % NXCD, xcd = wgid % NXCD, off = wgid / NXCD; wgid = (xcd < r ? xcd * (q + 1) : r * (q + 1) + (xcd - r) * q) + off; }
+        const int nig = WGM * nN, gid = wgid / nig, fm = gid * WGM;
+        u.pm = fm + ((wgid % nig) % WGM); u.pn = (wgid % nig) / WGM; return true;
+    }
+};
+template <class Epi>
+__device__ __forceinline__ void gemm_phase_x(PG8_LAS unsigned char* lds, const GemmX g, const OrderX& S, const Epi& E) {
+    static_assert(Epi::PERM, "gemm_phase_x epilogues use the PERM layout");
+    int lane; asm volatile("v_mbcnt_lo_u32_b32 %0, -1, 0\n\tv_mbcnt_hi_u32_b32 %0, -1, %0" : "=v"(lane));
+    const int wid = __builtin_amdgcn_readfirstlane((int)threadIdx.x >> 6), tid = wid * 64 + lane, wr = wid >> 2, wc = wid & 3, fr = lane & 15, fq = lane >> 4;
+    const int K = g.K, nt = K / BK;
+    unsigned voffA[2], voffB[2], voffX;
+#pragma unroll
+    for (int i = 0; i < 2; ++i) { int R, C; stage_rc(tid * 16 + i * 8192, R, C); const int Rb = (R & ~31) + perm32(R & 31);
+        voffA[i] = (unsigned)(R * K + C) * 2u; voffB[i] = (unsigned)(Rb * K + C) * 2u; }
+    { int R, C; stage_rc(wid * 256 + (lane & 15) * 16, R, C); voffX = (unsigned)(R * K + C) * 2u; }
+    const unsigned kstep = (unsigned)(BK * 2);
+    const unsigned hstep = (unsigned)HALF * (unsigned)K * 2u;
+    const unsigned tstep = 2u * hstep;
+    const unsigned xstep = 16u * (unsigned)K * 2u;
+    const unsigned ldsw = (unsigned)wid * 1024u;
+    const unsigned ldsx = (unsigned)wid * 256u;
+    const int aoff = lds_byte(wr * 64 + fr, fq * 8), boff = lds_byte(wc * 32 + fr, fq * 8), xoff = lds_byte(fr, fq * 8);
+    const bool xl = lane < 16;
+#define PG8_SA(b, h) (((b) * 2 + (h)) * HTB)
+#define PG8_SB(b, h) ((4 + (b) * 2 + (h)) * HTB)
+#define PG8_SX(b) (XS_OFF + (b) * 2048)
+#define PG8_STAGE(bufoff, gbase, uoff, voff) do { _Pragma("unroll") for (int _i = 0; _i < 2; ++_i) \
+        __builtin_amdgcn_global_load_lds((const unsigned*)((const char*)(gbase) + (size_t)(unsigned)((uoff) + (voff)[_i])), (PG8_LAS unsigned*)(lds + (bufoff) + ldsw + _i * 8192), 16, 0, 0); } while (0)
+#define PG8_STAGEX(bufoff, uoff) do { if (xl) __builtin_amdgcn_global_load_lds((const unsigned*)((const char*)(g.AX) + (size_t)(unsigned)((uoff) + voffX)), (PG8_LAS unsigned*)(lds + (bufoff) + ldsx), 16, 0, 0); } while (0)
+#define PG8_LDA(dst, b, h) do { _Pragma("unroll") for (int m = 0; m < 4; ++m) _Pragma("unroll") for (int k = 0; k < 2; ++k) dst[m][k] = *(const PG8_LAS bf16x8*)(lds + PG8_SA(b, h) + aoff + m * 2048 + k * 1024); } while (0)
+#define PG8_LDB(dst, b, h) do { _Pragma("unroll") for (int n = 0; n < 2; ++n) _Pragma("unroll") for (int k = 0; k < 2; ++k) dst[n][k] = *(const PG8_LAS bf16x8*)(lds + PG8_SB(b, h) + boff + n * 2048 + k * 1024); } while (0)
+#define PG8_LDX(dst, b) do { _Pragma("unroll") for (int k = 0; k < 2; ++k) dst[k] = *(const PG8_LAS bf16x8*)(lds + PG8_SX(b) + xoff + k * 1024); } while (0)
+#define PG8_MMA(ai, bj, At, Bt) do { __builtin_amdgcn_s_setprio(1); _Pragma("unroll") for (int m = 0; m < 4; ++m) _Pragma("unroll") for (int n = 0; n < 2; ++n) _Pragma("unroll") for (int k = 0; k < 2; ++k) \
+        acc[ai][bj][m][n] = __builtin_amdgcn_mfma_f32_16x16x32_bf16(Bt[n][k], At[m][k], acc[ai][bj][m][n], 0, 0, 0); __builtin_amdgcn_s_setprio(0); } while (0)
+#define PG8_MMAX() do { if (wr == 0) { _Pragma("unroll") for (int n = 0; n < 2; ++n) _Pragma("unroll") for (int k = 0; k < 2; ++k) accx[n] = __builtin_amdgcn_mfma_f32_16x16x32_bf16(B0[n][k], Ax[k], accx[n], 0, 0, 0); } \
+        else { _Pragma("unroll") for (int n = 0; n < 2; ++n) _Pragma("unroll") for (int k = 0; k < 2; ++k) accx[n] = __builtin_amdgcn_mfma_f32_16x16x32_bf16(B1[n][k], Ax[k], accx[n], 0, 0, 0); } } while (0)
+#define PG8_WAIT_V(n) asm volatile("s_waitcnt vmcnt(" #n ")" ::: "memory")
+#define PG8_WAIT_L(n) asm volatile("s_waitcnt lgkmcnt(" #n ")" ::: "memory")
+#define PG8_BAR __builtin_amdgcn_s_barrier()
+#define PG8_SCHED __builtin_amdgcn_sched_barrier(0)
+    Unit cur, nxt; int ui = 0;
+    if (!S.next(0, cur)) return;
+    f32x4 acc[2][2][4][2]; f32x4 accx[2];
+#pragma unroll
+    for (int a = 0; a < 2; ++a)
+#pragma unroll
+        for (int b = 0; b < 2; ++b)
+#pragma unroll
+            for (int m = 0; m < 4; ++m)
+#pragma unroll
+                for (int n = 0; n < 2; ++n) acc[a][b][m][n] = (f32x4){0.f, 0.f, 0.f, 0.f};
+    accx[0] = (f32x4){0.f, 0.f, 0.f, 0.f}; accx[1] = (f32x4){0.f, 0.f, 0.f, 0.f};
+    bf16x8 At[4][2], B0[2][2], B1[2][2], Ax[2];
+    unsigned cA = (unsigned)cur.pm * tstep, cB = (unsigned)cur.pn * tstep, cX = (unsigned)cur.pm * xstep;
+    PG8_STAGE(PG8_SB(0, 0), g.Bt, cB, voffB); PG8_STAGE(PG8_SB(0, 1), g.Bt, cB + hstep, voffB); PG8_STAGE(PG8_SA(0, 0), g.A, cA, voffA); PG8_STAGE(PG8_SA(0, 1), g.A, cA + hstep, voffA); PG8_STAGEX(PG8_SX(0), cX);
+    if (wr == 1) PG8_BAR;
+    PG8_WAIT_V(3); PG8_BAR;
+    PG8_STAGE(PG8_SB(1, 0), g.Bt, cB + kstep, voffB); PG8_STAGE(PG8_SA(1, 0), g.A, cA + kstep, voffA); PG8_STAGE(PG8_SB(1, 1), g.Bt, cB + hstep + kstep, voffB);
+    PG8_WAIT_V(6); PG8_BAR;
+    for (;;) {
+        const bool has_next = S.next(ui + 1, nxt);
+        const unsigned nA = has_next ? (unsigned)nxt.pm * tstep : cA, nB = has_next ? (unsigned)nxt.pn * tstep : cB, nX = has_next ? (unsigned)nxt.pm * xstep : cX;
+        for (int t = 0; t < nt; t += 2) {
+            const bool last = (t == nt - 2);
+            const unsigned a1 = cA + (unsigned)(t + 1) * kstep, x1 = cX + (unsigned)(t + 1) * kstep;
+            const unsigned a2 = last ? nA : cA + (unsigned)(t + 2) * kstep, b2 = last ? nB : cB + (unsigned)(t + 2) * kstep, x2 = last ? nX : cX + (unsigned)(t + 2) * kstep;
+            const unsigned a3 = a2 + kstep, b3 = b2 + kstep;
+            PG8_LDB(B0, 0, 0); PG8_LDB(B1, 0, 1); PG8_SCHED; PG8_LDA(At, 0, 0); PG8_STAGE(PG8_SA(1, 1), g.A, a1 + hstep, voffA); PG8_STAGEX(PG8_SX(1), x1);
+            PG8_WAIT_V(9); PG8_WAIT_L(0); PG8_BAR; PG8_MMA(0, 0, At, B0); PG8_MMA(0, 1, At, B1); PG8_BAR; PG8_SCHED;
+            PG8_LDA(At, 0, 1); PG8_LDX(Ax, 0); PG8_STAGE(PG8_SB(0, 0), g.Bt, b2, voffB); PG8_STAGE(PG8_SB(0, 1), g.Bt, b2 + hstep, voffB); PG8_STAGE(PG8_SA(0, 0), g.A, a2, voffA);
+            PG8_WAIT_V(9); PG8_WAIT_L(0); PG8_BAR; PG8_MMA(1, 0, At, B0); PG8_MMA(1, 1, At, B1); PG8_MMAX(); PG8_BAR; PG8_SCHED;
+            PG8_LDB(B0, 1, 0); PG8_LDB(B1, 1, 1); PG8_SCHED; PG8_LDA(At, 1, 0); PG8_STAGE(PG8_SA(0, 1), g.A, a2 + hstep, voffA); PG8_STAGEX(PG8_SX(0), x2);
+            PG8_WAIT_V(9); PG8_WAIT_L(0); PG8_BAR; PG8_MMA(0, 0, At, B0); PG8_MMA(0, 1, At, B1); PG8_BAR; PG8_SCHED;
+            PG8_LDA(At, 1, 1); PG8_LDX(Ax, 1); PG8_STAGE(PG8_SB(1, 0), g.Bt, b3, voffB); PG8_STAGE(PG8_SB(1, 1), g.Bt, b3 + hstep, voffB); PG8_STAGE(PG8_SA(1, 0), g.A, a3, voffA);
+            PG8_WAIT_V(9); PG8_WAIT_L(0); PG8_BAR; PG8_MMA(1, 0, At, B0); PG8_MMA(1, 1, At, B1); PG8_MMAX(); PG8_BAR; PG8_SCHED;
+        }
+        if (wr == 0) PG8_BAR;
+        E(acc, accx, cur, wr, wc, fr, fq);
+        if (!has_next) break;
+#pragma unroll
+        for (int a = 0; a < 2; ++a)
+#pragma unroll
+            for (int b = 0; b < 2; ++b)
+#pragma unroll
+                for (int m = 0; m < 4; ++m)
+#pragma unroll
+                    for (int n = 0; n < 2; ++n) acc[a][b][m][n] = (f32x4){0.f, 0.f, 0.f, 0.f};
+        accx[0] = (f32x4){0.f, 0.f, 0.f, 0.f}; accx[1] = (f32x4){0.f, 0.f, 0.f, 0.f};
+        cur = nxt; cA = nA; cB = nB; cX = nX; ++ui;
+        if (wr == 1) PG8_BAR;
+    }
+    PG8_WAIT_V(0);
+    PG8_BAR;
+#undef PG8_SA
+#undef PG8_SB
+#undef PG8_SX
+#undef PG8_STAGE
+#undef PG8_STAGEX
+#undef PG8_LDA
+#undef PG8_LDB
+#undef PG8_LDX
+#undef PG8_MMA
+#undef PG8_MMAX
+#undef PG8_WAIT_V
+#undef PG8_WAIT_L
+#undef PG8_BAR
+#undef PG8_SCHED
+}
+}
 #define RLX_AGENT __ATOMIC_RELAXED, __HIP_MEMORY_SCOPE_AGENT
 #define XB_TMO      128
 #define XB_XCNT(j)  (256  + 64 * (j))
@@ -287,204 +406,153 @@
 }
 
 namespace pg8 {
+template <class F> __device__ __forceinline__ void epi_drive(const F& f, const f32x4 (&acc)[2][2][4][2], const f32x4 (&accx)[2], const Unit& u, int wr, int wc, int fr, int fq) {
+    const int rowb = u.pm * BM + wr * 64 + fr, cb = wc * 32 + 8 * fq;
+#pragma unroll
+    for (int ai = 0; ai < 2; ++ai)
+#pragma unroll
+        for (int m = 0; m < 4; ++m)
+#pragma unroll
+            for (int bj = 0; bj < 2; ++bj) f.template elem<false>(rowb + ai * HALF + m * 16, u.pn, bj * HALF + cb, acc[ai][bj][m][0], acc[ai][bj][m][1]);
+    f.template elem<true>(MP + 16 * u.pm + fr, u.pn, wr * HALF + cb, accx[0], accx[1]);
+}
+#define EPI_OP() __device__ __forceinline__ void operator()(const f32x4 (&acc)[2][2][4][2], const f32x4 (&accx)[2], const Unit& u, int wr, int wc, int fr, int fq) const { epi_drive(*this, acc, accx, u, wr, wc, fr, fq); }
+__device__ __forceinline__ void st_bf8(bf16_t* p, const f32x4 v0, const f32x4 v1) { u32x4 w; w.x = pkbf(v0[0], v0[1]); w.y = pkbf(v0[2], v0[3]); w.z = pkbf(v1[0], v1[1]); w.w = pkbf(v1[2], v1[3]); *(u32x4*)p = w; }
+__device__ __forceinline__ void ld_bf8(const bf16_t* p, f32x4& a, f32x4& b) { const u32x4 w = *(const u32x4*)p; a = (f32x4){bflo(w.x), bfhi(w.x), bflo(w.y), bfhi(w.y)}; b = (f32x4){bflo(w.z), bfhi(w.z), bflo(w.w), bfhi(w.w)}; }
 struct EpiIn {
-    static constexpr bool PERM = true, AFTER_DRAIN = false;
+    static constexpr bool PERM = true;
     bf16_t* H; float* GLR; const float* rcos; const float* rsin; float* out;
-    __device__ __forceinline__ void operator()(const f32x4 (&acc)[2][2][4][2], const Unit& u, int wr, int wc, int fr, int fq) const {
-        const int pn = u.pn;
-        const int rowb = u.pm * BM + wr * 64 + fr;
-        const int cb = wc * 32 + 8 * fq;
-        if (pn == 38) {
-            if (cb < 16) {
-#pragma unroll
-                for (int ai = 0; ai < 2; ++ai)
-#pragma unroll
-                    for (int m = 0; m < 4; ++m) { float* gp = GLR + (size_t)(rowb + ai * HALF + m * 16) * 16 + cb; *(f32x4*)gp = acc[ai][0][m][0]; *(f32x4*)(gp + 4) = acc[ai][0][m][1]; }
+    template <bool SAMPLE> __device__ __forceinline__ void elem(int row, int pn, int cc, f32x4 v0, f32x4 v1) const {
+        if (pn == 38) { if (cc < 16) { float* gp = GLR + (size_t)row * 16 + cc; *(f32x4*)gp = v0; *(f32x4*)(gp + 4) = v1; } return; }
+        const int mode = pn < 2 ? 0 : pn < 8 ? 1 : pn < 12 ? 2 : pn < 18 ? 3 : pn < 24 ? 4 : pn < 30 ? 5 : 6;
+        bf16_t* hp = H + (size_t)row * HLD + pn * BM + cc;
+        if (mode == 0) { v0 = v0 * QSCALE_GLA; v1 = v1 * QSCALE_GLA; }
+        else if (mode == 2) {
+#pragma unroll
+            for (int e = 0; e < 4; ++e) { v0[e] = v0[e] * sigm(v0[e]); v1[e] = v1[e] * sigm(v1[e]); }
+        } else if (mode == 6) {
+#pragma unroll
+            for (int e = 0; e < 4; ++e) { v0[e] = sigm(v0[e]); v1[e] = sigm(v1[e]); }
+        } else if (mode >= 3) {
+            const int t = SAMPLE ? (row & 7) : (row & 8191);
+            const int pos = SAMPLE ? 8192 + t : t;
+            const int bidx = SAMPLE ? ((row - MP) >> 3) : (row >> 13);
+            const int kvsel = (mode == 5) ? 1 : 0;
+            const int pnr = (mode == 5) ? pn - 24 : pn - 18;
+            const int g = pnr >> 1, W = 128 << (2 * g);
+            const int hh = (pnr & 1) * 4 + (cc >> 6);
+            float* kvp = nullptr;
+            if (mode != 3) {
+                if (SAMPLE) kvp = out + ((g == 0) ? OFF_KVS0 : (g == 1) ? OFF_KVS1 : OFF_KVS2) + ((size_t)(bidx * 8 + t) * 2 + kvsel) * 512;
+                else if (t >= 8192 - W) kvp = out + ((g == 0) ? OFF_KVP0 : (g == 1) ? OFF_KVP1 : OFF_KVP2) + ((size_t)(bidx * W + (t - (8192 - W))) * 2 + kvsel) * 512;
             }
-            return;
-        }
-        const int mode = pn < 2 ? 0 : pn < 8 ? 1 : pn < 12 ? 2 : pn < 18 ? 3 : pn < 24 ? 4 : pn < 30 ? 5 : 6;
-        const bool sample = u.pm >= 64;
-        const int kvsel = (mode == 5) ? 1 : 0;
-        const int pnr = (mode == 5) ? pn - 24 : pn - 18;
-        const int g = pnr >> 1;
-        const int W = 128 << (2 * g);
-        const size_t offs = (g == 0) ? OFF_KVS0 : (g == 1) ? OFF_KVS1 : OFF_KVS2;
-        const size_t offp = (g == 0) ? OFF_KVP0 : (g == 1) ? OFF_KVP1 : OFF_KVP2;
-#pragma unroll
-        for (int ai = 0; ai < 2; ++ai)
-#pragma unroll
-            for (int m = 0; m < 4; ++m) {
-                const int row = rowb + ai * HALF + m * 16;
-                bf16_t* hp = H + (size_t)row * HLD + pn * BM + cb;
-                const int t = sample ? (row & 7) : (row & 8191);
-                const int pos = sample ? 8192 + t : t;
-                const int bidx = sample ? ((row - MP) >> 3) : (row >> 13);
-                float* kvp = nullptr;
-                if (mode == 4 || mode == 5) {
-                    if (sample) kvp = out + offs + ((size_t)(bidx * 8 + t) * 2 + kvsel) * 512;
-                    else if (t >= 8192 - W) kvp = out + offp + ((size_t)(bidx * W + (t - (8192 - W))) * 2 + kvsel) * 512;
-                }
-#pragma unroll
-                for (int bj = 0; bj < 2; ++bj) {
-                    f32x4 v0 = acc[ai][bj][m][0], v1 = acc[ai][bj][m][1];
-                    const int cc = bj * HALF + cb;
-                    const int hh = (pnr & 1) * 4 + (cc >> 6);
-                    if (mode == 0) { v0 = v0 * QSCALE_GLA; v1 = v1 * QSCALE_GLA; }
-                    else if (mode == 2) {
-#pragma unroll
-                        for (int e = 0; e < 4; ++e) { v0[e] = v0[e] * sigm(v0[e]); v1[e] = v1[e] * sigm(v1[e]); }
-                    } else if (mode == 6) {
-#pragma unroll
-                        for (int e = 0; e < 4; ++e) { v0[e] = sigm(v0[e]); v1[e] = sigm(v1[e]); }
-                    } else if (mode == 3 || mode == 4) {
-                        const int i0 = (cc & 63) >> 1;
-                        const f32x4 cs = *(const f32x4*)(rcos + pos * 32 + i0), sn = *(const f32x4*)(rsin + pos * 32 + i0);
-                        const f32x4 x1 = {v0[0], v0[2], v1[0], v1[2]}, x2 = {v0[1], v0[3], v1[1], v1[3]};
-                        f32x4 y1 = x1 * cs - x2 * sn, y2 = x2 * cs + x1 * sn;
-                        if (mode == 4) { if (kvp) { float* o = kvp + hh * 64 + i0; *(f32x4*)o = y1; *(f32x4*)(o + 32) = y2; } }
-                        else { y1 = y1 * QSCALE_DIL; y2 = y2 * QSCALE_DIL; }
-                        v0 = (f32x4){y1[0], y2[0], y1[1], y2[1]}; v1 = (f32x4){y1[2], y2[2], y1[3], y2[3]};
-                    } else if (mode == 5) {
-                        if (kvp) { float* o = kvp + hh * 64 + (cc & 63); *(f32x4*)o = v0; *(f32x4*)(o + 4) = v1; }
-                    }
-                    u32x4 w; w.x = pkbf(v0[0], v0[1]); w.y = pkbf(v0[2], v0[3]); w.z = pkbf(v1[0], v1[1]); w.w = pkbf(v1[2], v1[3]);
-                    *(u32x4*)(hp + bj * HALF) = w;
-                }
+            if (mode == 5) { if (kvp) { float* o = kvp + hh * 64 + (cc & 63); *(f32x4*)o = v0; *(f32x4*)(o + 4) = v1; } }
+            else {
+                const int i0 = (cc & 63) >> 1;
+                const f32x4 cs = *(const f32x4*)(rcos + pos * 32 + i0), sn = *(const f32x4*)(rsin + pos * 32 + i0);
+                const f32x4 x1 = {v0[0], v0[2], v1[0], v1[2]}, x2 = {v0[1], v0[3], v1[1], v1[3]};
+                f32x4 y1 = x1 * cs - x2 * sn, y2 = x2 * cs + x1 * sn;
+                if (mode == 4) { if (kvp) { float* o = kvp + hh * 64 + i0; *(f32x4*)o = y1; *(f32x4*)(o + 32) = y2; } }
+                else { y1 = y1 * QSCALE_DIL; y2 = y2 * QSCALE_DIL; }
+                v0 = (f32x4){y1[0], y2[0], y1[1], y2[1]}; v1 = (f32x4){y1[2], y2[2], y1[3], y2[3]};
             }
-    }
+        }
+        st_bf8(hp, v0, v1);
+    }
+    EPI_OP()
 };
 struct EpiGateT {
-    static constexpr bool PERM = true, AFTER_DRAIN = false;
+    static constexpr bool PERM = true;
     const bf16_t* G; int gld; float* T;
-    __device__ __forceinline__ void operator()(const f32x4 (&acc)[2][2][4][2], const Unit& u, int wr, int wc, int fr, int fq) const {
-        const int rowb = u.pm * BM + wr * 64 + fr, col0 = u.pn * BM + wc * 32 + 8 * fq;
-#pragma unroll
-        for (int ai = 0; ai < 2; ++ai)
-#pragma unroll
-            for (int m = 0; m < 4; ++m) { const size_t row = rowb + ai * HALF + m * 16;
-#pragma unroll
-                for (int bj = 0; bj < 2; ++bj) { const int c = col0 + bj * HALF; const u32x4 gw = *(const u32x4*)(G + row * gld + c);
-                    f32x4 v0 = acc[ai][bj][m][0], v1 = acc[ai][bj][m][1];
-                    v0 = v0 * (f32x4){bflo(gw.x), bfhi(gw.x), bflo(gw.y), bfhi(gw.y)}; v1 = v1 * (f32x4){bflo(gw.z), bfhi(gw.z), bflo(gw.w), bfhi(gw.w)};
-                    float* tp = T + row * DM + c; *(f32x4*)tp = v0; *(f32x4*)(tp + 4) = v1; } }
-    }
+    template <bool SAMPLE> __device__ __forceinline__ void elem(int row, int pn, int cc, f32x4 v0, f32x4 v1) const {
+        const int c = pn * BM + cc; f32x4 g0, g1; ld_bf8(G + (size_t)row * gld + c, g0, g1);
+        float* tp = T + (size_t)row * DM + c; *(f32x4*)tp = v0 * g0; *(f32x4*)(tp + 4) = v1 * g1;
+    }
+    EPI_OP()
 };
 struct EpiGateM {
-    static constexpr bool PERM = true, AFTER_DRAIN = false;
+    static constexpr bool PERM = true;
     const bf16_t* G; int gld; const float* T; bf16_t* O;
-    __device__ __forceinline__ void operator()(const f32x4 (&acc)[2][2][4][2], const Unit& u, int wr, int wc, int fr, int fq) const {
-        const int rowb = u.pm * BM + wr * 64 + fr, col0 = u.pn * BM + wc * 32 + 8 * fq;
-#pragma unroll
-        for (int ai = 0; ai < 2; ++ai)
-#pragma unroll
-            for (int m = 0; m < 4; ++m) { const size_t row = rowb + ai * HALF + m * 16;
-#pragma unroll
-                for (int bj = 0; bj < 2; ++bj) { const int c = col0 + bj * HALF; const u32x4 gw = *(const u32x4*)(G + row * gld + c);
-                    const float* tp = T + row * DM + c; const f32x4 t0 = *(const f32x4*)tp, t1 = *(const f32x4*)(tp + 4);
-                    f32x4 v0 = acc[ai][bj][m][0], v1 = acc[ai][bj][m][1];
-                    v0 = t0 + v0 * (f32x4){bflo(gw.x), bfhi(gw.x), bflo(gw.y), bfhi(gw.y)}; v1 = t1 + v1 * (f32x4){bflo(gw.z), bfhi(gw.z), bflo(gw.w), bfhi(gw.w)};
-                    u32x4 w; w.x = pkbf(v0[0], v0[1]); w.y = pkbf(v0[2], v0[3]); w.z = pkbf(v1[0], v1[1]); w.w = pkbf(v1[2], v1[3]);
-                    *(u32x4*)(O + row * DM + c) = w; } }
-    }
+    template <bool SAMPLE> __device__ __forceinline__ void elem(int row, int pn, int cc, f32x4 v0, f32x4 v1) const {
+        const int c = pn * BM + cc; f32x4 g0, g1; ld_bf8(G + (size_t)row * gld + c, g0, g1);
+        const float* tp = T + (size_t)row * DM + c; const f32x4 t0 = *(const f32x4*)tp, t1 = *(const f32x4*)(tp + 4);
+        st_bf8(O + (size_t)row * DM + c, t0 + v0 * g0, t1 + v1 * g1);
+    }
+    EPI_OP()
 };
 struct EpiRes {
-    static constexpr bool PERM = true, AFTER_DRAIN = false;
+    static constexpr bool PERM = true;
     const float* resP; const float* resS; float* R;
-    __device__ __forceinline__ void operator()(const f32x4 (&acc)[2][2][4][2], const Unit& u, int wr, int wc, int fr, int fq) const {
-        const int rowb = u.pm * BM + wr * 64 + fr, col0 = u.pn * BM + wc * 32 + 8 * fq;
-        const float* rb = (u.pm >= 64) ? resS - (size_t)MP * DM : resP;
-#pragma unroll
-        for (int ai = 0; ai < 2; ++ai)
-#pragma unroll
-            for (int m = 0; m < 4; ++m) { const size_t row = rowb + ai * HALF + m * 16;
-#pragma unroll
-                for (int bj = 0; bj < 2; ++bj) { const int c = col0 + bj * HALF; const float* xp = rb + row * DM + c;
-                    const f32x4 x0 = *(const f32x4*)xp, x1 = *(const f32x4*)(xp + 4);
-                    float* rp = R + row * DM + c; *(f32x4*)rp = x0 * ALPHA + acc[ai][bj][m][0]; *(f32x4*)(rp + 4) = x1 * ALPHA + acc[ai][bj][m][1]; } }
-    }
+    template <bool SAMPLE> __device__ __forceinline__ void elem(int row, int pn, int cc, f32x4 v0, f32x4 v1) const {
+        const int c = pn * BM + cc; const float* xp = (SAMPLE ? resS + (size_t)(row - MP) * DM : resP + (size_t)row * DM) + c;
+        const f32x4 x0 = *(const f32x4*)xp, x1 = *(const f32x4*)(xp + 4);
+        float* rp = R + (size_t)row * DM + c; *(f32x4*)rp = x0 * ALPHA + v0; *(f32x4*)(rp + 4) = x1 * ALPHA + v1;
+    }
+    EPI_OP()
 };
 struct EpiF32 {
-    static constexpr bool PERM = true, AFTER_DRAIN = false;
+    static constexpr bool PERM = true;
     float* O;
-    __device__ __forceinline__ void operator()(const f32x4 (&acc)[2][2][4][2], const Unit& u, int wr, int wc, int fr, int fq) const {
-        const int rowb = u.pm * BM + wr * 64 + fr, col0 = u.pn * BM + wc * 32 + 8 * fq;
-#pragma unroll
-        for (int ai = 0; ai < 2; ++ai)
-#pragma unroll
-            for (int m = 0; m < 4; ++m) { const size_t row = rowb + ai * HALF + m * 16;
-#pragma unroll
-                for (int bj = 0; bj < 2; ++bj) { float* rp = O + row * DM + col0 + bj * HALF; *(f32x4*)rp = acc[ai][bj][m][0]; *(f32x4*)(rp + 4) = acc[ai][bj][m][1]; } }
-    }
+    template <bool SAMPLE> __device__ __forceinline__ void elem(int row, int pn, int cc, f32x4 v0, f32x4 v1) const { float* rp = O + (size_t)row * DM + pn * BM + cc; *(f32x4*)rp = v0; *(f32x4*)(rp + 4) = v1; }
+    EPI_OP()
 };
 struct EpiPle {
-    static constexpr bool PERM = true, AFTER_DRAIN = false;
+    static constexpr bool PERM = true;
     const float* X2; const float* PP; float* R;
-    __device__ __forceinline__ void operator()(const f32x4 (&acc)[2][2][4][2], const Unit& u, int wr, int wc, int fr, int fq) const {
-        const int rowb = u.pm * BM + wr * 64 + fr, col0 = u.pn * BM + wc * 32 + 8 * fq;
-#pragma unroll
-        for (int ai = 0; ai < 2; ++ai)
-#pragma unroll
-            for (int m = 0; m < 4; ++m) { const size_t row = rowb + ai * HALF + m * 16;
-#pragma unroll
-                for (int bj = 0; bj < 2; ++bj) { const size_t o = row * DM + col0 + bj * HALF;
-                    const f32x4 x0 = *(const f32x4*)(X2 + o), x1 = *(const f32x4*)(X2 + o + 4), p0 = *(const f32x4*)(PP + o), p1 = *(const f32x4*)(PP + o + 4);
-                    f32x4 a0 = acc[ai][bj][m][0], a1 = acc[ai][bj][m][1];
-#pragma unroll
-                    for (int e = 0; e < 4; ++e) { a0[e] = sigm(a0[e]); a1[e] = sigm(a1[e]); }
-                    *(f32x4*)(R + o) = x0 * ALPHA + a0 * p0; *(f32x4*)(R + o + 4) = x1 * ALPHA + a1 * p1; } }
-    }
+    template <bool SAMPLE> __device__ __forceinline__ void elem(int row, int pn, int cc, f32x4 a0, f32x4 a1) const {
+        const size_t o = (size_t)row * DM + pn * BM + cc;
+        const f32x4 x0 = *(const f32x4*)(X2 + o), x1 = *(const f32x4*)(X2 + o + 4), p0 = *(const f32x4*)(PP + o), p1 = *(const f32x4*)(PP + o + 4);
+#pragma unroll
+        for (int e = 0; e < 4; ++e) { a0[e] = sigm(a0[e]); a1[e] = sigm(a1[e]); }
+        *(f32x4*)(R + o) = x0 * ALPHA + a0 * p0; *(f32x4*)(R + o + 4) = x1 * ALPHA + a1 * p1;
+    }
+    EPI_OP()
 };
 struct EpiA {
-    static constexpr bool PERM = true, AFTER_DRAIN = false;
+    static constexpr bool PERM = true;
     bf16_t* AB; float* out;
-    __device__ __forceinline__ void operator()(const f32x4 (&acc)[2][2][4][2], const Unit& u, int wr, int wc, int fr, int fq) const {
-        const int rowb = u.pm * BM + wr * 64 + fr, col0 = u.pn * BM + wc * 32 + 8 * fq;
-        const bool sample = u.pm >= 64;
-#pragma unroll
-        for (int ai = 0; ai < 2; ++ai)
-#pragma unroll
-            for (int m = 0; m < 4; ++m) { const int row = rowb + ai * HALF + m * 16;
-                float* cp = nullptr;
-                if (sample) { const int t = row & 7; if (t >= 6) cp = out + OFF_CS + ((size_t)((row - MP) >> 3) * 2 + (t - 6)) * FF; }
-                else { const int t = row & 8191; if (t >= 8190) cp = out + OFF_CP + ((size_t)(row >> 13) * 2 + (t - 8190)) * FF; }
-#pragma unroll
-                for (int bj = 0; bj < 2; ++bj) { const int c = col0 + bj * HALF; const f32x4 v0 = acc[ai][bj][m][0], v1 = acc[ai][bj][m][1];
-                    if (cp) { *(f32x4*)(cp + c) = v0; *(f32x4*)(cp + c + 4) = v1; }
-                    u32x4 w; w.x = pkbf(v0[0], v0[1]); w.y = pkbf(v0[2], v0[3]); w.z = pkbf(v1[0], v1[1]); w.w = pkbf(v1[2], v1[3]);
-                    *(u32x4*)(AB + (size_t)row * FF + c) = w; } }
-    }
+    template <bool SAMPLE> __device__ __forceinline__ void elem(int row, int pn, int cc, f32x4 v0, f32x4 v1) const {
+        const int c = pn * BM + cc; float* cp = nullptr;
+        if (SAMPLE) { const int t = row & 7; if (t >= 6) cp = out + OFF_CS + ((size_t)((row - MP) >> 3) * 2 + (t - 6)) * FF; }
+        else { const int t = row & 8191; if (t >= 8190) cp = out + OFF_CP + ((size_t)(row >> 13) * 2 + (t - 8190)) * FF; }
+        if (cp) { *(f32x4*)(cp + c) = v0; *(f32x4*)(cp + c + 4) = v1; }
+        st_bf8(AB + (size_t)row * FF + c, v0, v1);
+    }
+    EPI_OP()
 };
 struct EpiU {
-    static constexpr bool PERM = true, AFTER_DRAIN = false;
+    static constexpr bool PERM = true;
     const bf16_t* AB; const float* cprev; const float* cw; const float* cbias; bf16_t* HM;
-    __device__ __forceinline__ void ld8(const bf16_t* p, f32x4& a, f32x4& b) const { const u32x4 w = *(const u32x4*)p; a = (f32x4){bflo(w.x), bfhi(w.x), bflo(w.y), bfhi(w.y)}; b = (f32x4){bflo(w.z), bfhi(w.z), bflo(w.w), bfhi(w.w)}; }
-    __device__ __forceinline__ void operator()(const f32x4 (&acc)[2][2][4][2], const Unit& u, int wr, int wc, int fr, int fq) const {
+    struct CW { f32x4 w0a, w0b, w1a, w1b, w2a, w2b, cba, cbb; };
+    __device__ __forceinline__ CW ldw(int c) const { CW q; q.w0a = *(const f32x4*)(cw + c); q.w0b = *(const f32x4*)(cw + c + 4); q.w1a = *(const f32x4*)(cw + FF + c); q.w1b = *(const f32x4*)(cw + FF + c + 4);
+        q.w2a = *(const f32x4*)(cw + 2 * FF + c); q.w2b = *(const f32x4*)(cw + 2 * FF + c + 4); q.cba = *(const f32x4*)(cbias + c); q.cbb = *(const f32x4*)(cbias + c + 4); return q; }
+    template <bool SAMPLE> __device__ __forceinline__ void elem(int row, int c, const CW& q, const f32x4 u0, const f32x4 u1) const {
+        const int t = SAMPLE ? (row & 7) : (row & 8191);
+        f32x4 a0a, a0b, a1a = {0.f, 0.f, 0.f, 0.f}, a1b = a1a, a2a = a1a, a2b = a1a;
+        ld_bf8(AB + (size_t)row * FF + c, a0a, a0b);
+        if (t >= 1) ld_bf8(AB + (size_t)(row - 1) * FF + c, a1a, a1b);
+        else if (SAMPLE) { const float* p = cprev + ((size_t)((row - MP) >> 3) * 2 + 1) * FF + c; a1a = *(const f32x4*)p; a1b = *(const f32x4*)(p + 4); }
+        if (t >= 2) ld_bf8(AB + (size_t)(row - 2) * FF + c, a2a, a2b);
+        else if (SAMPLE) { const float* p = cprev + ((size_t)((row - MP) >> 3) * 2 + t) * FF + c; a2a = *(const f32x4*)p; a2b = *(const f32x4*)(p + 4); }
+        const f32x4 ca = q.cba + q.w0a * a2a + q.w1a * a1a + q.w2a * a0a, cbv = q.cbb + q.w0b * a2b + q.w1b * a1b + q.w2b * a0b;
+        const f32x2 g0 = gelu_pk((f32x2){ca[0], ca[1]}), g1 = gelu_pk((f32x2){ca[2], ca[3]}), g2 = gelu_pk((f32x2){cbv[0], cbv[1]}), g3 = gelu_pk((f32x2){cbv[2], cbv[3]});
+        u32x4 w; w.x = pkbf(g0.x * u0[0], g0.y * u0[1]); w.y = pkbf(g1.x * u0[2], g1.y * u0[3]); w.z = pkbf(g2.x * u1[0], g2.y * u1[1]); w.w = pkbf(g3.x * u1[2], g3.y * u1[3]);
+        *(u32x4*)(HM + (size_t)row * FF + c) = w;
+    }
+    __device__ __forceinline__ void operator()(const f32x4 (&acc)[2][2][4][2], const f32x4 (&accx)[2], const Unit& u, int wr, int wc, int fr, int fq) const {
         const int rowb = u.pm * BM + wr * 64 + fr, col0 = u.pn * BM + wc * 32 + 8 * fq;
-        const bool sample = u.pm >= 64;
 #pragma unroll
         for (int bj = 0; bj < 2; ++bj) {
-            const int c = col0 + bj * HALF;
-            const f32x4 w0a = *(const f32x4*)(cw + c), w0b = *(const f32x4*)(cw + c + 4), w1a = *(const f32x4*)(cw + FF + c), w1b = *(const f32x4*)(cw + FF + c + 4);
-            const f32x4 w2a = *(const f32x4*)(cw + 2 * FF + c), w2b = *(const f32x4*)(cw + 2 * FF + c + 4), cba = *(const f32x4*)(cbias + c), cbb = *(const f32x4*)(cbias + c + 4);
+            const CW q = ldw(col0 + bj * HALF);
 #pragma unroll
             for (int ai = 0; ai < 2; ++ai)
 #pragma unroll
-                for (int m = 0; m < 4; ++m) { const int row = rowb + ai * HALF + m * 16; const int t = sample ? (row & 7) : (row & 8191);
-                    f32x4 a0a, a0b, a1a = {0.f, 0.f, 0.f, 0.f}, a1b = a1a, a2a = a1a, a2b = a1a;
-                    ld8(AB + (size_t)row * FF + c, a0a, a0b);
-                    if (t >= 1) ld8(AB + (size_t)(row - 1) * FF + c, a1a, a1b);
-                    else if (sample) { const float* p = cprev + ((size_t)((row - MP) >> 3) * 2 + 1) * FF + c; a1a = *(const f32x4*)p; a1b = *(const f32x4*)(p + 4); }
-                    if (t >= 2) ld8(AB + (size_t)(row - 2) * FF + c, a2a, a2b);
-                    else if (sample) { const float* p = cprev + ((size_t)((row - MP) >> 3) * 2 + t) * FF + c; a2a = *(const f32x4*)p; a2b = *(const f32x4*)(p + 4); }
-                    const f32x4 ca = cba + w0a * a2a + w1a * a1a + w2a * a0a, cbv = cbb + w0b * a2b + w1b * a1b + w2b * a0b;
-                    const f32x2 g0 = gelu_pk((f32x2){ca[0], ca[1]}), g1 = gelu_pk((f32x2){ca[2], ca[3]}), g2 = gelu_pk((f32x2){cbv[0], cbv[1]}), g3 = gelu_pk((f32x2){cbv[2], cbv[3]});
-                    const f32x4 u0 = acc[ai][bj][m][0], u1 = acc[ai][bj][m][1];
-                    u32x4 w; w.x = pkbf(g0.x * u0[0], g0.y * u0[1]); w.y = pkbf(g1.x * u0[2], g1.y * u0[3]); w.z = pkbf(g2.x * u1[0], g2.y * u1[1]); w.w = pkbf(g3.x * u1[2], g3.y * u1[3]);
-                    *(u32x4*)(HM + (size_t)row * FF + c) = w; }
+                for (int m = 0; m < 4; ++m) elem<false>(rowb + ai * HALF + m * 16, col0 + bj * HALF, q, acc[ai][bj][m][0], acc[ai][bj][m][1]);
+            if (bj == wr) elem<true>(MP + 16 * u.pm + fr, col0 + bj * HALF, q, accx[0], accx[1]);
         }
     }
 };
+#undef EPI_OP
 }
 
 __device__ const float kRopeInv[32] = {
@@ -566,52 +634,74 @@
     lsum = l; mx = m;
 }
 
-__device__ __forceinline__ void attn_prompt_unit(LAS unsigned char* lds, int unit, const bf16* H, bf16* OAT, float* LSE, int tid, int lane, int wid) {
-    const int g = unit >> 10, rem = unit & 1023, b = rem >> 9, rem2 = rem & 511, h = rem2 >> 6, x = rem2 & 63;
-    const int sh = 2 * g, r = 1 << sh;
-    const int nqb = 64 >> sh;
-    const int c = x / nqb, qb = x % nqb;
-    const int rowbase = b * TP;
-    const int jk0 = 128 * qb - 128;
-    const int colk = C_DK + g * 512 + h * 64, colv = C_DV + g * 512 + h * 64, colq = C_DQ + g * 512 + h * 64;
+struct AttnU { int g, b, h, c, qb, r; };
+__device__ __forceinline__ AttnU attn_decode_unit_id(int unit) {
+    AttnU u; u.g = unit >> 10; const int rem = unit & 1023; u.b = rem >> 9; const int rem2 = rem & 511; u.h = rem2 >> 6; const int x = rem2 & 63;
+    const int sh = 2 * u.g; u.r = 1 << sh; const int nqb = 64 >> sh; u.c = x / nqb; u.qb = x % nqb; return u;
+}
+__device__ __forceinline__ void attn_tile_fetch(const AttnU& u, const bf16* H, int tid, int lane, int wid, u32x4 (&tv)[8], bf16x8& qf0, bf16x8& qf1) {
+    const int rowbase = u.b * TP, jk0 = 128 * u.qb - 128;
+    const int colk = C_DK + u.g * 512 + u.h * 64, colv = C_DV + u.g * 512 + u.h * 64, colq = C_DQ + u.g * 512 + u.h * 64;
 #pragma unroll
     for (int i = 0; i < 8; ++i) {
         const int p = tid + 512 * i, kv = p >> 11, rr = (p & 2047) >> 3, pc = p & 7;
         const int jk = jk0 + rr;
         u32x4 val = {0u, 0u, 0u, 0u};
-        if (jk >= 0) val = *(const u32x4*)(H + (size_t)(rowbase + jk * r + c) * HLD + (kv ? colv : colk) + pc * 8);
-        *(LAS u32x4*)(lds + (kv ? AT_VOFF : 0) + rr * AT_PITCH + pc * 16) = val;
-    }
-    if (tid < 256) { const int kv = tid >> 7, rr = 256 + ((tid & 127) >> 3), pc = tid & 7; *(LAS u32x4*)(lds + (kv ? AT_VOFF : 0) + rr * AT_PITCH + pc * 16) = (u32x4){0u, 0u, 0u, 0u}; }
-    __syncthreads();
-    {
-        const int fr = lane & 15, g4 = lane >> 4;
-        const int jq = 128 * qb + 16 * wid + fr;
-        const size_t qrow = (size_t)(rowbase + jq * r + c);
-        const bf16* qp = H + qrow * HLD + colq + 8 * g4;
-        const bf16x8 qf0 = *(const bf16x8*)qp, qf1 = *(const bf16x8*)(qp + 32);
-        f32x4 sc[5][2];
-#pragma unroll
-        for (int ks = 0; ks < 5; ++ks)
-#pragma unroll
-            for (int be = 0; be < 2; ++be) {
-                const int krow = 16 * wid + 32 * ks + 8 * (fr >> 2) + 4 * be + (fr & 3);
-                const LAS unsigned char* kp = lds + krow * AT_PITCH + 16 * g4;
-                const bf16x8 k0 = *(const LAS bf16x8*)kp, k1 = *(const LAS bf16x8*)(kp + 64);
-                f32x4 a = {0.f, 0.f, 0.f, 0.f}; a = MFMA16(k0, qf0, a); a = MFMA16(k1, qf1, a); sc[ks][be] = a;
-            }
-        bf16x8 pf[5]; float l, mx;
-        attn_softmax(sc, 16 * wid, 128 + 16 * wid + fr, (qb == 0) ? 128 : 0, 256, g4, pf, l, mx);
-        f32x4 oT[4];
-#pragma unroll
-        for (int db = 0; db < 4; ++db) { oT[db] = (f32x4){0.f, 0.f, 0.f, 0.f};
-#pragma unroll
-            for (int ks = 0; ks < 5; ++ks) { const bf16x8 vf = ld_tr(lds + AT_VOFF, AT_PITCH, 16 * wid + 32 * ks, 32 * db, lane); oT[db] = MFMA16(vf, pf[ks], oT[db]); } }
-        const float il = 1.0f / l;
-        bf16* op = OAT + ((size_t)g * MROWS + qrow) * 512 + h * 64 + 4 * g4;
-#pragma unroll
-        for (int db = 0; db < 4; ++db) { u32x2 w; w.x = pkbf(oT[db][0] * il, oT[db][1] * il); w.y = pkbf(oT[db][2] * il, oT[db][3] * il); *(u32x2*)(op + 16 * db) = w; }
-        if (g4 == 0) LSE[((size_t)g * MROWS + qrow) * 8 + h] = mx + __log2f(l);
+        if (jk >= 0) val = *(const u32x4*)(H + (size_t)(rowbase + jk * u.r + u.c) * HLD + (kv ? colv : colk) + pc * 8);
+        tv[i] = val;
+    }
+    const int jq = 128 * u.qb + 16 * wid + (lane & 15);
+    const bf16* qp = H + (size_t)(rowbase + jq * u.r + u.c) * HLD + colq + 8 * (lane >> 4);
+    qf0 = *(const bf16x8*)qp; qf1 = *(const bf16x8*)(qp + 32);
+}
+__device__ __forceinline__ void attn_tile_store(LAS unsigned char* buf, int tid, const u32x4 (&tv)[8]) {
+#pragma unroll
+    for (int i = 0; i < 8; ++i) { const int p = tid + 512 * i, kv = p >> 11, rr = (p & 2047) >> 3, pc = p & 7; *(LAS u32x4*)(buf + (kv ? AT_VOFF : 0) + rr * AT_PITCH + pc * 16) = tv[i]; }
+}
+constexpr int AT_BUF = 2 * 272 * 144;
+__device__ __forceinline__ void attn_prompt_phase(LAS unsigned char* lds, int u0, int ustep, int uend, const bf16* H, bf16* OAT, float* LSE, int tid, int lane, int wid) {
+    if (u0 >= uend) return;
+    { const int bsel = tid >> 8, t2 = tid & 255, kv = t2 >> 7, rr = 256 + ((t2 & 127) >> 3), pc = t2 & 7; *(LAS u32x4*)(lds + bsel * AT_BUF + (kv ? AT_VOFF : 0) + rr * AT_PITCH + pc * 16) = (u32x4){0u, 0u, 0u, 0u}; }
+    u32x4 tv[8]; bf16x8 qf0, qf1;
+    AttnU cur = attn_decode_unit_id(u0);
+    attn_tile_fetch(cur, H, tid, lane, wid, tv, qf0, qf1);
+    attn_tile_store(lds, tid, tv);
+    int it = 0;
+    for (int unit = u0; unit < uend; unit += ustep, ++it) {
+        LAS unsigned char* buf = lds + (it & 1) * AT_BUF;
+        __syncthreads();
+        const bool has_next = (unit + ustep) < uend;
+        AttnU nxt = cur; bf16x8 nq0 = qf0, nq1 = qf1;
+        if (has_next) { nxt = attn_decode_unit_id(unit + ustep); attn_tile_fetch(nxt, H, tid, lane, wid, tv, nq0, nq1); }
+        {
+            const int fr = lane & 15, g4 = lane >> 4;
+            const int jq = 128 * cur.qb + 16 * wid + fr;
+            const size_t qrow = (size_t)(cur.b * TP + jq * cur.r + cur.c);
+            f32x4 sc[5][2];
+#pragma unroll
+            for (int ks = 0; ks < 5; ++ks)
+#pragma unroll
+                for (int be = 0; be < 2; ++be) {
+                    const int krow = 16 * wid + 32 * ks + 8 * (fr >> 2) + 4 * be + (fr & 3);
+                    const LAS unsigned char* kp = buf + krow * AT_PITCH + 16 * g4;
+                    const bf16x8 k0 = *(const LAS bf16x8*)kp, k1 = *(const LAS bf16x8*)(kp + 64);
+                    f32x4 a = {0.f, 0.f, 0.f, 0.f}; a = MFMA16(k0, qf0, a); a = MFMA16(k1, qf1, a); sc[ks][be] = a;
+                }
+            bf16x8 pf[5]; float l, mx;
+            attn_softmax(sc, 16 * wid, 128 + 16 * wid + fr, (cur.qb == 0) ? 128 : 0, 256, g4, pf, l, mx);
+            f32x4 oT[4];
+#pragma unroll
+            for (int db = 0; db < 4; ++db) { oT[db] = (f32x4){0.f, 0.f, 0.f, 0.f};
+#pragma unroll
+                for (int ks = 0; ks < 5; ++ks) { const bf16x8 vf = ld_tr(buf + AT_VOFF, AT_PITCH, 16 * wid + 32 * ks, 32 * db, lane); oT[db] = MFMA16(vf, pf[ks], oT[db]); } }
+            const float il = 1.0f / l;
+            bf16* op = OAT + ((size_t)cur.g * MROWS + qrow) * 512 + cur.h * 64 + 4 * g4;
+#pragma unroll
+            for (int db = 0; db < 4; ++db) { u32x2 w; w.x = pkbf(oT[db][0] * il, oT[db][1] * il); w.y = pkbf(oT[db][2] * il, oT[db][3] * il); *(u32x2*)(op + 16 * db) = w; }
+            if (g4 == 0) LSE[((size_t)cur.g * MROWS + qrow) * 8 + cur.h] = mx + __log2f(l);
+        }
+        if (has_next) attn_tile_store(lds + ((it + 1) & 1) * AT_BUF, tid, tv);
+        cur = nxt; qf0 = nq0; qf1 = nq1;
     }
     __syncthreads();
 }
@@ -630,17 +720,27 @@
     const bf16x8 qf0 = *(const bf16x8*)qp, qf1 = *(const bf16x8*)(qp + 32);
     f32x4 sc[5][2];
 #pragma unroll
-    for (int ks = 0; ks < 4; ++ks)
-#pragma unroll
-        for (int be = 0; be < 2; ++be) {
-            const int key = 32 * ks + 8 * (fr >> 2) + 4 * be + (fr & 3);
-            const float* kp = cache + (size_t)(c + r * key) * 1024 + 4 * g4;
-            const f32x4 lo0 = *(const f32x4*)kp, hi0 = *(const f32x4*)(kp + 32), lo1 = *(const f32x4*)(kp + 16), hi1 = *(const f32x4*)(kp + 48);
-            u32x4 w0, w1;
-            w0.x = pkbf(lo0[0], hi0[0]); w0.y = pkbf(lo0[1], hi0[1]); w0.z = pkbf(lo0[2], hi0[2]); w0.w = pkbf(lo0[3], hi0[3]);
-            w1.x = pkbf(lo1[0], hi1[0]); w1.y = pkbf(lo1[1], hi1[1]); w1.z = pkbf(lo1[2], hi1[2]); w1.w = pkbf(lo1[3], hi1[3]);
-            f32x4 a = {0.f, 0.f, 0.f, 0.f}; a = MFMA16(__builtin_bit_cast(bf16x8, w0), qf0, a); a = MFMA16(__builtin_bit_cast(bf16x8, w1), qf1, a); sc[ks][be] = a;
-        }
+    for (int kh2 = 0; kh2 < 2; ++kh2) {
+        f32x4 kl[2][2][4];
+#pragma unroll
+        for (int k2 = 0; k2 < 2; ++k2)
+#pragma unroll
+            for (int be = 0; be < 2; ++be) {
+                const int key = 32 * (2 * kh2 + k2) + 8 * (fr >> 2) + 4 * be + (fr & 3);
+                const float* kp = cache + (size_t)(c + r * key) * 1024 + 4 * g4;
+                kl[k2][be][0] = *(const f32x4*)kp; kl[k2][be][1] = *(const f32x4*)(kp + 32); kl[k2][be][2] = *(const f32x4*)(kp + 16); kl[k2][be][3] = *(const f32x4*)(kp + 48);
+            }
+#pragma unroll
+        for (int k2 = 0; k2 < 2; ++k2)
+#pragma unroll
+            for (int be = 0; be < 2; ++be) {
+                const f32x4 lo0 = kl[k2][be][0], hi0 = kl[k2][be][1], lo1 = kl[k2][be][2], hi1 = kl[k2][be][3];
+                u32x4 w0, w1;
+                w0.x = pkbf(lo0[0], hi0[0]); w0.y = pkbf(lo0[1], hi0[1]); w0.z = pkbf(lo0[2], hi0[2]); w0.w = pkbf(lo0[3], hi0[3]);
+                w1.x = pkbf(lo1[0], hi1[0]); w1.y = pkbf(lo1[1], hi1[1]); w1.z = pkbf(lo1[2], hi1[2]); w1.w = pkbf(lo1[3], hi1[3]);
+                f32x4 a = {0.f, 0.f, 0.f, 0.f}; a = MFMA16(__builtin_bit_cast(bf16x8, w0), qf0, a); a = MFMA16(__builtin_bit_cast(bf16x8, w1), qf1, a); sc[2 * kh2 + k2][be] = a;
+            }
+    }
 #pragma unroll
     for (int be = 0; be < 2; ++be) {
         const int i = 8 * (fr >> 2) + 4 * be + (fr & 3);
@@ -648,22 +748,34 @@
         if (i < nnew) { const bf16* kp = H + (nrow0 + c + r * i) * HLD + colk + 8 * g4; k0 = *(const bf16x8*)kp; k1 = *(const bf16x8*)(kp + 32); }
         f32x4 a = {0.f, 0.f, 0.f, 0.f}; a = MFMA16(k0, qf0, a); a = MFMA16(k1, qf1, a); sc[4][be] = a;
     }
+    f32x4 vl[2][8];
+#pragma unroll
+    for (int ks = 0; ks < 2; ++ks)
+#pragma unroll
+        for (int i = 0; i < 8; ++i) { const int rr = 4 * i + g4; vl[ks][i] = *(const f32x4*)(cache + (size_t)(c + r * (32 * ks + rr)) * 1024 + 512 + 4 * fr); }
+    u32x4 vn[4];
+#pragma unroll
+    for (int i = 0; i < 4; ++i) { const int rr = 8 * i + (lane >> 3), pc = lane & 7; vn[i] = (u32x4){0u, 0u, 0u, 0u};
+        if (rr < nnew) vn[i] = *(const u32x4*)(H + (nrow0 + c + r * rr) * HLD + colv + pc * 8); }
     bf16x8 pf[5]; float l, mx;
     attn_softmax(sc, 0, 128 + fr, 0, 128 + nnew, g4, pf, l, mx);
     f32x4 oT[4];
 #pragma unroll
     for (int db = 0; db < 4; ++db) oT[db] = (f32x4){0.f, 0.f, 0.f, 0.f};
+    f32x4 vl2[2][8];
+#pragma unroll
+    for (int ks = 0; ks < 2; ++ks)
+#pragma unroll
+        for (int i = 0; i < 8; ++i) { const int rr = 4 * i + g4; vl2[ks][i] = *(const f32x4*)(cache + (size_t)(c + r * (32 * (ks + 2) + rr)) * 1024 + 512 + 4 * fr); }
 #pragma unroll
     for (int ks = 0; ks < 5; ++ks) {
         if (ks < 4) {
 #pragma unroll
-            for (int i = 0; i < 8; ++i) { const int rr = 4 * i + g4; const f32x4 v = *(const f32x4*)(cache + (size_t)(c + r * (32 * ks + rr)) * 1024 + 512 + 4 * fr);
+            for (int i = 0; i < 8; ++i) { const int rr = 4 * i + g4; const f32x4 v = (ks < 2) ? vl[ks & 1][i] : vl2[ks & 1][i];
                 u32x2 w; w.x = pkbf(v[0], v[1]); w.y = pkbf(v[2], v[3]); *(LAS u32x2*)(wl + rr * AT_PITCH + fr * 8) = w; }
         } else {
 #pragma unroll
-            for (int i = 0; i < 4; ++i) { const int rr = 8 * i + (lane >> 3), pc = lane & 7; u32x4 val = {0u, 0u, 0u, 0u};
-                if (rr < nnew) val = *(const u32x4*)(H + (nrow0 + c + r * rr) * HLD + colv + pc * 8);
-                *(LAS u32x4*)(wl + rr * AT_PITCH + pc * 16) = val; }
+            for (int i = 0; i < 4; ++i) { const int rr = 8 * i + (lane >> 3), pc = lane & 7; *(LAS u32x4*)(wl + rr * AT_PITCH + pc * 16) = vn[i]; }
         }
 #pragma unroll
         for (int db = 0; db < 4; ++db) { const bf16x8 vf = ld_tr(wl, AT_PITCH, 0, 32 * db, lane); oT[db] = MFMA16(vf, pf[ks], oT[db]); }
@@ -789,26 +901,31 @@
 #pragma unroll
     for (int i = 0; i < 4; ++i) { const int idx = tid + 512 * i, s = idx >> 8, v = idx & 255; vv[idx] = bf2f(H[(row0 + s) * HLD + C_GV + h * 256 + v]); }
     __syncthreads();
-    if (tid < 64) { const int t = tid >> 3, s = tid & 7; float a = 0.f;
-        if (s <= t) for (int k = 0; k < 128; ++k) a += qb[t * 128 + k] * kb[s * 128 + k];
-        Am[tid] = a; }
+    { const int pair = tid >> 3, part = tid & 7, t = pair >> 3, s2 = pair & 7; float a = 0.f;
+#pragma unroll
+      for (int k = 0; k < 16; ++k) a += qb[t * 128 + part * 16 + k] * kb[s2 * 128 + part * 16 + k];
+      a += __shfl_xor(a, 1); a += __shfl_xor(a, 2); a += __shfl_xor(a, 4);
+      if (part == 0) Am[pair] = (s2 <= t) ? a : 0.f; }
     {
         const int v = tid & 255, kh = tid >> 8;
         float o[8], vs[8];
 #pragma unroll
         for (int t = 0; t < 8; ++t) { o[t] = 0.f; vs[t] = vv[t * 256 + v]; }
-        const float* S0 = state + ((size_t)(b * 4 + h) * 128) * 256 + v;
-        float* S1 = out + OFF_GSS + ((size_t)(b * 4 + h) * 128) * 256 + v;
-#pragma unroll 4
+        const float* S0 = state + ((size_t)(b * 4 + h) * 128 + kh * 64) * 256 + v;
+        float* S1 = out + OFF_GSS + ((size_t)(b * 4 + h) * 128 + kh * 64) * 256 + v;
+        float s0v[64];
+#pragma unroll
+        for (int kk = 0; kk < 64; ++kk) s0v[kk] = S0[(size_t)kk * 256];
+#pragma unroll
         for (int kk = 0; kk < 64; ++kk) {
             const int k = kh * 64 + kk;
-            const float s0 = S0[(size_t)k * 256];
+            const float s0 = s0v[kk];
             const LAS f32x4* cp = (const LAS f32x4*)(coef + k * 24);
             const f32x4 c0 = cp[0], c1 = cp[1], c2 = cp[2], c3 = cp[3]; const float d7 = coef[k * 24 + 16];
             o[0] += c0[0] * s0; o[1] += c0[1] * s0; o[2] += c0[2] * s0; o[3] += c0[3] * s0; o[4] += c1[0] * s0; o[5] += c1[1] * s0; o[6] += c1[2] * s0; o[7] += c1[3] * s0;
             float sn = d7 * s0;
             sn += c2[0] * vs[0]; sn += c2[1] * vs[1]; sn += c2[2] * vs[2]; sn += c2[3] * vs[3]; sn += c3[0] * vs[4]; sn += c3[1] * vs[5]; sn += c3[2] * vs[6]; sn += c3[3] * vs[7];
-            S1[(size_t)k * 256] = sn;
+            S1[(size_t)kk * 256] = sn;
         }
 #pragma unroll
         for (int t = 0; t < 8; ++t) op[(kh * 8 + t) * 256 + v] = o[t];
@@ -971,6 +1088,8 @@
     const unsigned lo = __builtin_amdgcn_readfirstlane(t[0]), hi = __builtin_amdgcn_readfirstlane(t[1]);
     return (T*)(GAS T*)(((unsigned long long)hi << 32) | lo);
 }
+__device__ __forceinline__ int lane_id_fresh() { int l; asm volatile("v_mbcnt_lo_u32_b32 %0, -1, 0\n\tv_mbcnt_hi_u32_b32 %0, -1, %0" : "=v"(l)); return l; }
+#define PHASE_IDS() const int lane = lane_id_fresh(); const int tid = wid * 64 + lane; const int gt = bx * NTHREADS + tid; (void)gt
 struct Args { const float* in[28]; float* outp; unsigned char* wsp; int ph_lo, ph_hi; };
 constexpr int N_PHASES = 14;
 #define x_prompt (ldp<const float>(lds, 0))
@@ -1037,12 +1156,12 @@
 __global__ void __launch_bounds__(NTHREADS, 2) mk_fwd(Args args) {
     extern __shared__ __attribute__((aligned(16))) unsigned char lds_raw[];
     LAS unsigned char* lds = (LAS unsigned char*)lds_raw;
-    const int tid = threadIdx.x, lane = tid & 63, wid = __builtin_amdgcn_readfirstlane(tid >> 6);
+    const int wid = __builtin_amdgcn_readfirstlane((int)threadIdx.x >> 6);
     const int G = gridDim.x, bx = blockIdx.x;
     const int gw = bx * NWAVES + wid, NGW = G * NWAVES;
-    const int gt = bx * NTHREADS + tid, NGT = G * NTHREADS;
-    if (tid < 4) ((LAS unsigned*)(lds + LDS_MISC))[tid] = 0u;
-    if (tid == 0) {
+    const int NGT = G * NTHREADS;
+    if (threadIdx.x < 4) ((LAS unsigned*)(lds + LDS_MISC))[threadIdx.x] = 0u;
+    if (threadIdx.x == 0) {
         LAS unsigned long long* tab = (LAS unsigned long long*)(lds + LDS_TAB);
 #pragma unroll
         for (int i = 0; i < 28; ++i) tab[i] = (unsigned long long)args.in[i];
@@ -1061,6 +1180,7 @@
 #define SEAM(k) do { if (IN(k) && IN((k) + 1)) xcd_barrier(bar); } while (0)
 
     if (IN(0)) {
+        PHASE_IDS();
         LAS float* scr = (LAS float*)(lds + wid * 16384);
         constexpr int I_IN = 16 * 305, I_BG = 16 * 32, I_BD = 8 * 32, I_OUT = 16 * 32, I_UP = 16 * 176, I_DN = 44 * 32, I_PG = 16 * 32, I_PP = 4 * 32;
         constexpr int NITEMS = I_IN + I_BG + I_BD + I_OUT + I_UP + I_DN + I_PG + I_PP;
@@ -1120,26 +1240,34 @@
     SEAM(0);
 
     if (IN(1)) {
-        pg8::Gemm g{XB, BIN, MROWS, NIN, DM}; pg8::StaticOrder S; S.init(MROWS, NIN, G, bx);
+        pg8::GemmX g{XB, XB + (size_t)MP * DM, BIN, NIN, DM}; pg8::OrderX S; S.init(NIN, G, bx);
         pg8::EpiIn E{H, GLR, RCOS, RSIN, out};
-        pg8::gemm_phase<pg8::EpiIn, pg8::StaticOrder, true, true>(lds, g, S, E);
+        pg8::gemm_phase_x<pg8::EpiIn>(lds, g, S, E);
     }
     SEAM(1);
 
     if (IN(2)) {
+        PHASE_IDS();
         const bool dec_first = (bx & 1) != 0;
-        if (dec_first) { for (int u = bx; u < 1664; u += G) attn_dec_unit(lds, u, ck0, ck1, ck2, H, OAT, LSE, lane, wid); __syncthreads(); }
-        for (int u = bx; u < 256; u += G) g1_unit(lds, u, H, GLR, w_gk_b, b_gk, LBUF, DC, tid, lane, wid);
+#ifndef P2R_DEC
+#define P2R_DEC 1
+#define P2R_G1 1
+#define P2R_GS 1
+#define P2R_ATT 1
+#endif
+        if (dec_first) { for (int rep = 0; rep < P2R_DEC; ++rep) for (int u = bx; u < 1664; u += G) attn_dec_unit(lds, u, ck0, ck1, ck2, H, OAT, LSE, lane, wid); __syncthreads(); }
+        for (int rep = 0; rep < P2R_G1; ++rep) for (int u = bx; u < 256; u += G) g1_unit(lds, u, H, GLR, w_gk_b, b_gk, LBUF, DC, tid, lane, wid);
         __syncthreads();
-        for (int u = bx; u < 512; u += G) gla_sample_unit(lds, u, H, GLR, w_gk_b, b_gk, state_gla, gla_norm, out, OG, tid, lane, wid);
+        for (int rep = 0; rep < P2R_GS; ++rep) for (int u = bx; u < 512; u += G) gla_sample_unit(lds, u, H, GLR, w_gk_b, b_gk, state_gla, gla_norm, out, OG, tid, lane, wid);
         __syncthreads();
-        for (int u = bx; u < 3072; u += G) attn_prompt_unit(lds, u, H, OAT, LSE, tid, lane, wid);
+        for (int rep = 0; rep < P2R_ATT; ++rep) attn_prompt_phase(lds, bx, G, 3072, H, OAT, LSE, tid, lane, wid);
         __syncthreads();
-        if (!dec_first) { for (int u = bx; u < 1664; u += G) attn_dec_unit(lds, u, ck0, ck1, ck2, H, OAT, LSE, lane, wid); }
+        if (!dec_first) { for (int rep = 0; rep < P2R_DEC; ++rep) for (int u = bx; u < 1664; u += G) attn_dec_unit(lds, u, ck0, ck1, ck2, H, OAT, LSE, lane, wid); }
     }
     SEAM(2);
 
     if (IN(3)) {
+        PHASE_IDS();
         for (int e = gt; e < 8 * 32768; e += NGT) {
             const int bh = e >> 15, idx = e & 32767, v = idx >> 7, k = idx & 127;
             float s = 0.f;
@@ -1171,52 +1299,53 @@
     SEAM(3);
 
     if (IN(4)) {
+        PHASE_IDS();
         for (int u = bx; u < 256; u += G) { g3_unit(lds, u, H, GLR, w_gk_b, b_gk, SBUF, gla_norm, OG, tid, lane, wid); __syncthreads(); }
     }
     SEAM(4);
 
     if (IN(5)) {
-        { pg8::Gemm g{OG, BBG, MROWS, DM, DM}; pg8::StaticOrder S; S.init(MROWS, DM, G, bx); pg8::EpiGateT E{H + C_GA, HLD, T};
-          pg8::gemm_phase<pg8::EpiGateT, pg8::StaticOrder, true, true>(lds, g, S, E); }
+        { pg8::GemmX g{OG, OG + (size_t)MP * DM, BBG, DM, DM}; pg8::OrderX S; S.init(DM, G, bx); pg8::EpiGateT E{H + C_GA, HLD, T};
+          pg8::gemm_phase_x<pg8::EpiGateT>(lds, g, S, E); }
         __syncthreads();
-        { pg8::Gemm g{OD, BBD, MROWS, DM, 512}; pg8::StaticOrder S; S.init(MROWS, DM, G, bx); pg8::EpiGateM E{H + C_GB, HLD, T, MB};
-          pg8::gemm_phase<pg8::EpiGateM, pg8::StaticOrder, true, true>(lds, g, S, E); }
+        { pg8::GemmX g{OD, OD + (size_t)MP * 512, BBD, DM, 512}; pg8::OrderX S; S.init(DM, G, bx); pg8::EpiGateM E{H + C_GB, HLD, T, MB};
+          pg8::gemm_phase_x<pg8::EpiGateM>(lds, g, S, E); }
     }
     SEAM(5);
 
     if (IN(6)) {
-        { pg8::Gemm g{MB, BOUT, MROWS, DM, DM}; pg8::StaticOrder S; S.init(MROWS, DM, G, bx); pg8::EpiRes E{x_prompt, x_sample, R};
-          pg8::gemm_phase<pg8::EpiRes, pg8::StaticOrder, true, true>(lds, g, S, E); }
+        { pg8::GemmX g{MB, MB + (size_t)MP * DM, BOUT, DM, DM}; pg8::OrderX S; S.init(DM, G, bx); pg8::EpiRes E{x_prompt, x_sample, R};
+          pg8::gemm_phase_x<pg8::EpiRes>(lds, g, S, E); }
         __syncthreads();
-        { pg8::Gemm g{PEB, BPP, MROWS, DM, 256}; pg8::StaticOrder S; S.init(MROWS, DM, G, bx); pg8::EpiF32 E{PP};
-          pg8::gemm_phase<pg8::EpiF32, pg8::StaticOrder, true, true>(lds, g, S, E); }
+        { pg8::GemmX g{PEB, PEB + (size_t)MP * 256, BPP, DM, 256}; pg8::OrderX S; S.init(DM, G, bx); pg8::EpiF32 E{PP};
+          pg8::gemm_phase_x<pg8::EpiF32>(lds, g, S, E); }
     }
     SEAM(6);
-    if (IN(7)) ln_pass(R, ln1_g, ln1_b, X1, X1B, gw, NGW, lane);
+    if (IN(7)) { PHASE_IDS(); ln_pass(R, ln1_g, ln1_b, X1, X1B, gw, NGW, lane); }
     SEAM(7);
     if (IN(8)) {
-        pg8::Gemm g{X1B, BUP, MROWS, FF, DM}; pg8::StaticOrder S; S.init(MROWS, FF, G, bx); pg8::EpiA E{AB, out};
-        pg8::gemm_phase<pg8::EpiA, pg8::StaticOrder, true, true>(lds, g, S, E);
+        pg8::GemmX g{X1B, X1B + (size_t)MP * DM, BUP, FF, DM}; pg8::OrderX S; S.init(FF, G, bx); pg8::EpiA E{AB, out};
+        pg8::gemm_phase_x<pg8::EpiA>(lds, g, S, E);
     }
     SEAM(8);
     if (IN(9)) {
-        pg8::Gemm g{X1B, BUP + (size_t)FF * DM, MROWS, FF, DM}; pg8::StaticOrder S; S.init(MROWS, FF, G, bx); pg8::EpiU E{AB, cache_conv, conv_w, conv_b, HM};
-        pg8::gemm_phase<pg8::EpiU, pg8::StaticOrder, true, true>(lds, g, S, E);
+        pg8::GemmX g{X1B, X1B + (size_t)MP * DM, BUP + (size_t)FF * DM, FF, DM}; pg8::OrderX S; S.init(FF, G, bx); pg8::EpiU E{AB, cache_conv, conv_w, conv_b, HM};
+        pg8::gemm_phase_x<pg8::EpiU>(lds, g, S, E);
     }
     SEAM(9);
     if (IN(10)) {
-        pg8::Gemm g{HM, BDN, MROWS, DM, FF}; pg8::StaticOrder S; S.init(MROWS, DM, G, bx); pg8::EpiRes E{X1, X1 + (size_t)MP * DM, R};
-        pg8::gemm_phase<pg8::EpiRes, pg8::StaticOrder, true, true>(lds, g, S, E);
+        pg8::GemmX g{HM, HM + (size_t)MP * FF, BDN, DM, FF}; pg8::OrderX S; S.init(DM, G, bx); pg8::EpiRes E{X1, X1 + (size_t)MP * DM, R};
+        pg8::gemm_phase_x<pg8::EpiRes>(lds, g, S, E);
     }
     SEAM(10);
-    if (IN(11)) ln_pass(R, ln2_g, ln2_b, X2, X2B, gw, NGW, lane);
+    if (IN(11)) { PHASE_IDS(); ln_pass(R, ln2_g, ln2_b, X2, X2B, gw, NGW, lane); }
     SEAM(11);
     if (IN(12)) {
-        pg8::Gemm g{X2B, BPG, MROWS, DM, DM}; pg8::StaticOrder S; S.init(MROWS, DM, G, bx); pg8::EpiPle E{X2, PP, R};
-        pg8::gemm_phase<pg8::EpiPle, pg8::StaticOrder, true, true>(lds, g, S, E);
+        pg8::GemmX g{X2B, X2B + (size_t)MP * DM, BPG, DM, DM}; pg8::OrderX S; S.init(DM, G, bx); pg8::EpiPle E{X2, PP, R};
+        pg8::gemm_phase_x<pg8::EpiPle>(lds, g, S, E);
     }
     SEAM(12);
-    if (IN(13)) ln_pass(R, ln3_g, ln3_b, out + OFF_Y, nullptr, gw, NGW, lane);
+    if (IN(13)) { PHASE_IDS(); ln_pass(R, ln3_g, ln3_b, out + OFF_Y, nullptr, gw, NGW, lane); }
 #undef IN
 #undef SEAM
 }
@@ -1301,5 +1430,9 @@
     for (int i = 0; i < 28; ++i) a.in[i] = (const float*)d_in[i];
     a.outp = (float*)d_out; a.wsp = (unsigned char*)d_ws;
     if (MK_N_LAUNCHES == 1) { a.ph_lo = 0; a.ph_hi = N_PHASES; hipLaunchKernelGGL(mk_fwd, dim3(grid), dim3(NTHREADS), LDS_BYTES, stream, a); }
-    else { for (int p = 0; p < N_PHASES; ++p) { a.ph_lo = p; a.ph_hi = p + 1; hipLaunchKernelGGL(mk_fwd, dim3(grid), dim3(NTHREADS), LDS_BYTES, stream, a); } }
-}
+    else { for (int p = 0; p < N_PHASES; ++p) { a.ph_lo = p; a.ph_hi = p + 1; hipLaunchKernelGGL(mk_fwd, dim3(grid), dim3(NTHREADS), LDS_BYTES, stream, a);
+#ifdef MK_DUPMASK
+            if ((MK_DUPMASK >> p) & 1) hipLaunchKernelGGL(mk_fwd, dim3(grid), dim3(NTHREADS), LDS_BYTES, stream, a);
+#endif
+        } }
+}
```

Measured after the change: 1.594 ms. -12.6%, faster.
